# Performance work log

Hardware: AMD Instinct MI355X
Metric: run time of the kernel (lower is better)

Reference implementation:

```python
"""Hybrid chunk-causal streaming-encoder trunk, DEPTH consecutive residual layers.

Inputs : x (BATCH, SEQ, D_MODEL) float32 plus all learned parameters (per-layer stacks).
Output : (BATCH, SEQ, D_MODEL), the residual stream after DEPTH layers, with the meta tokens dropped.

The 16 learned meta tokens are prepended, so the working length is L = N_META + SEQ.
Even layers: pre-RMSNorm -> ONE combined input projection whose columns are split between
  [RG-LRU recurrent branch | RG-LRU GeLU gate | FoX q | FoX k | FoX v | FoX forget logits].
  The head-group outputs are concatenated and passed through ONE output projection. Then pre-RMSNorm -> SwiGLU.
Odd layers : pre-RMSNorm -> multi-scale retention (chunkwise-recurrent form, chunk-causal), then pre-RMSNorm -> SwiGLU.
"""
import jax, jax.numpy as jnp
from jax import lax

D_MODEL = 4096
BATCH = 4
SEQ = 4096
DEPTH = 2

CHUNK = 64
N_META = 16
Q_BLOCK = 128
RMS_EPS = 1e-6

LRU_WIDTH = D_MODEL // 2
LRU_BLOCKS = 16
LRU_BLOCK_DIM = LRU_WIDTH // LRU_BLOCKS
CONV_WIDTH = 4
LRU_C = 8.0
FOX_HEADS = 16
FOX_HEAD_DIM = (D_MODEL // 2) // FOX_HEADS
FOX_WIDTH = FOX_HEADS * FOX_HEAD_DIM
AB_IN = 2 * LRU_WIDTH + 3 * FOX_WIDTH + FOX_HEADS
AB_MIX = LRU_WIDTH + FOX_WIDTH

RET_HEADS = 16
RET_QK_DIM = D_MODEL // RET_HEADS
RET_V_DIM = 2 * D_MODEL // RET_HEADS
RET_QK_WIDTH = RET_HEADS * RET_QK_DIM
RET_V_WIDTH = RET_HEADS * RET_V_DIM
RET_IN = 2 * RET_QK_WIDTH + 2 * RET_V_WIDTH
ROPE_BASE = 10000.0

D_FF = -(-8 * D_MODEL // (3 * 256)) * 256

N_EVEN = (DEPTH + 1) // 2
N_ODD = DEPTH // 2


def rms_norm(x, g):
    xf = x.astype(jnp.float32)
    y = xf * lax.rsqrt(jnp.mean(xf * xf, axis=-1, keepdims=True) + RMS_EPS)
    return (y * g.astype(jnp.float32)).astype(x.dtype)


def swiglu(x, w_gate, w_up, w_down):
    return (jax.nn.silu(x @ w_gate) * (x @ w_up)) @ w_down


def causal_depthwise_conv(x, w, b):
    L = x.shape[1]
    K = w.shape[0]
    xp = jnp.pad(x, ((0, 0), (K - 1, 0), (0, 0)))
    y = b
    for j in range(K):
        y = y + xp[:, j:j + L] * w[j]
    return y


def rg_lru(x, w_a, b_a, w_x, b_x, lam):
    Bsz, L, C = x.shape
    xb = x.reshape(Bsz, L, LRU_BLOCKS, LRU_BLOCK_DIM)
    r = jax.nn.sigmoid(jnp.einsum('blnc,ncd->blnd', xb, w_a).reshape(Bsz, L, C) + b_a)
    i = jax.nn.sigmoid(jnp.einsum('blnc,ncd->blnd', xb, w_x).reshape(Bsz, L, C) + b_x)
    log_a = -LRU_C * jax.nn.softplus(-lam.astype(jnp.float32)) * r.astype(jnp.float32)
    a = jnp.exp(log_a)
    gated_x = jnp.sqrt(-jnp.expm1(2.0 * log_a)) * (i * x).astype(jnp.float32)

    def combine(p, q):
        a1, b1 = p
        a2, b2 = q
        return a1 * a2, a2 * b1 + b2

    _, h = lax.associative_scan(combine, (a, gated_x), axis=1)
    return h.astype(x.dtype)


def forgetting_attention(q, k, v, f_logit):
    Bsz, L, H, Dh = q.shape
    log_f = jax.nn.log_sigmoid(f_logit.astype(jnp.float32))
    cum = jnp.cumsum(log_f, axis=1).transpose(0, 2, 1)
    n_blocks = -(-L // Q_BLOCK)
    pad = n_blocks * Q_BLOCK - L
    qp = jnp.pad(q, ((0, 0), (0, pad), (0, 0), (0, 0)))
    cq = jnp.pad(cum, ((0, 0), (0, 0), (0, pad)))
    scale = Dh ** -0.5
    key_pos = jnp.arange(L)

    def block(i):
        start = i * Q_BLOCK
        qb = lax.dynamic_slice_in_dim(qp, start, Q_BLOCK, axis=1)
        cb = lax.dynamic_slice_in_dim(cq, start, Q_BLOCK, axis=2)
        s = jnp.einsum('bqhd,bkhd->bhqk', qb, k).astype(jnp.float32) * scale
        s = s + cb[..., None] - cum[:, :, None, :]
        qpos = start + jnp.arange(Q_BLOCK)
        s = jnp.where(key_pos[None, :] <= qpos[:, None], s, -jnp.inf)
        p = jax.nn.softmax(s, axis=-1).astype(v.dtype)
        return jnp.einsum('bhqk,bkhd->bqhd', p, v)

    out = lax.map(block, jnp.arange(n_blocks))
    out = out.transpose(1, 0, 2, 3, 4).reshape(Bsz, n_blocks * Q_BLOCK, H, Dh)
    return out[:, :L]


def lru_fox_mixer(h, w_in, b_f, conv_w, conv_b, w_a, b_a, w_x, b_x, lam, q_norm, k_norm, w_out):
    Bsz, L, _ = h.shape
    z = h @ w_in
    cuts = [LRU_WIDTH, 2 * LRU_WIDTH, 2 * LRU_WIDTH + FOX_WIDTH,
            2 * LRU_WIDTH + 2 * FOX_WIDTH, 2 * LRU_WIDTH + 3 * FOX_WIDTH]
    x_lru, gate, q, k, v, f = jnp.split(z, cuts, axis=-1)
    x_lru = causal_depthwise_conv(x_lru, conv_w, conv_b)
    y_lru = rg_lru(x_lru, w_a, b_a, w_x, b_x, lam) * jax.nn.gelu(gate)
    q = rms_norm(q.reshape(Bsz, L, FOX_HEADS, FOX_HEAD_DIM), q_norm)
    k = rms_norm(k.reshape(Bsz, L, FOX_HEADS, FOX_HEAD_DIM), k_norm)
    v = v.reshape(Bsz, L, FOX_HEADS, FOX_HEAD_DIM)
    y_fox = forgetting_attention(q, k, v, f + b_f).reshape(Bsz, L, FOX_WIDTH)
    return jnp.concatenate([y_lru, y_fox.astype(y_lru.dtype)], axis=-1) @ w_out


def rotary(x, pos):
    half = x.shape[-1] // 2
    inv = ROPE_BASE ** (-jnp.arange(half, dtype=jnp.float32) / half)
    ang = pos[:, None].astype(jnp.float32) * inv[None, :]
    cos = jnp.cos(ang)[None, :, None, :]
    sin = jnp.sin(ang)[None, :, None, :]
    xf = x.astype(jnp.float32)
    x1, x2 = xf[..., :half], xf[..., half:]
    return jnp.concatenate([x1 * cos - x2 * sin, x1 * sin + x2 * cos], axis=-1).astype(x.dtype)


def retention_mixer(h, w_in, ret_norm, w_out):
    Bsz, L, _ = h.shape
    z = h @ w_in
    q, k, v, g = jnp.split(z, [RET_QK_WIDTH, 2 * RET_QK_WIDTH, 2 * RET_QK_WIDTH + RET_V_WIDTH], axis=-1)
    pos = jnp.arange(L)
    q = rotary(q.reshape(Bsz, L, RET_HEADS, RET_QK_DIM), pos)
    k = rotary(k.reshape(Bsz, L, RET_HEADS, RET_QK_DIM), pos) * (RET_QK_DIM ** -0.5)
    v = v.reshape(Bsz, L, RET_HEADS, RET_V_DIM)
    lead = (-N_META) % CHUNK
    padw = ((0, 0), (lead, 0), (0, 0), (0, 0))
    Lp = L + lead
    n_chunks = Lp // CHUNK

    def to_chunks(t):
        return jnp.pad(t, padw).reshape(Bsz, n_chunks, CHUNK, RET_HEADS, -1).transpose(1, 0, 3, 2, 4)

    qc, kc, vc = to_chunks(q), to_chunks(k), to_chunks(v)
    log_gamma = jnp.log(1.0 - 2.0 ** (-5.0 - jnp.arange(RET_HEADS, dtype=jnp.float32)))
    idx = jnp.arange(CHUNK, dtype=jnp.float32)
    intra_decay = jnp.exp(log_gamma[:, None, None] * jnp.abs(idx[:, None] - idx[None, :]))
    q_decay = jnp.exp(log_gamma[:, None] * (idx + 1.0))[..., None]
    k_decay = jnp.exp(log_gamma[:, None] * (CHUNK - 1.0 - idx))[..., None]
    chunk_decay = jnp.exp(log_gamma * CHUNK)[:, None, None]

    def step(S, inp):
        qb, kb, vb = inp
        s = jnp.einsum('bhcd,bhmd->bhcm', qb, kb) * intra_decay
        o = jnp.einsum('bhcm,bhme->bhce', s, vb) + jnp.einsum('bhcd,bhde->bhce', qb * q_decay, S)
        S = S * chunk_decay + jnp.einsum('bhmd,bhme->bhde', kb * k_decay, vb)
        return S, o

    S0 = jnp.zeros((Bsz, RET_HEADS, RET_QK_DIM, RET_V_DIM), jnp.float32)
    _, o = lax.scan(step, S0, (qc, kc, vc))
    o = o.transpose(1, 0, 3, 2, 4).reshape(Bsz, Lp, RET_HEADS, RET_V_DIM)[:, lead:]
    o = rms_norm(o, ret_norm.reshape(RET_HEADS, RET_V_DIM)).reshape(Bsz, L, RET_V_WIDTH).astype(h.dtype)
    return (jax.nn.silu(g) * o) @ w_out


def setup_inputs(seed: int = 0) -> dict:
    key = jax.random.key(seed)
    ks = jax.random.split(key, 24)
    f32 = jnp.float32

    def nrm(k, shape, fan_in):
        return jax.random.normal(k, shape, f32) * (fan_in ** -0.5)

    def gain(k, shape):
        return 1.0 + 0.01 * jax.random.normal(k, shape, f32)

    def small(k, shape):
        return 0.01 * jax.random.normal(k, shape, f32)

    a0 = jax.random.uniform(ks[11], (N_EVEN, LRU_WIDTH), f32, 0.9, 0.999)
    p = a0 ** (1.0 / LRU_C)
    lam = jnp.log(p) - jnp.log1p(-p)
    return {
        "x": jax.random.normal(ks[0], (BATCH, SEQ, D_MODEL), f32),
        "meta_tokens": jax.random.normal(ks[1], (N_META, D_MODEL), f32),
        "ab_norm": gain(ks[2], (N_EVEN, D_MODEL)),
        "ab_w_in": nrm(ks[3], (N_EVEN, D_MODEL, AB_IN), D_MODEL),
        "ab_b_f": 2.0 + 0.1 * jax.random.normal(ks[4], (N_EVEN, FOX_HEADS), f32),
        "ab_conv_w": nrm(ks[5], (N_EVEN, CONV_WIDTH, LRU_WIDTH), CONV_WIDTH),
        "ab_conv_b": small(ks[6], (N_EVEN, LRU_WIDTH)),
        "ab_w_a": nrm(ks[7], (N_EVEN, LRU_BLOCKS, LRU_BLOCK_DIM, LRU_BLOCK_DIM), LRU_BLOCK_DIM),
        "ab_b_a": small(ks[8], (N_EVEN, LRU_WIDTH)),
        "ab_w_x": nrm(ks[9], (N_EVEN, LRU_BLOCKS, LRU_BLOCK_DIM, LRU_BLOCK_DIM), LRU_BLOCK_DIM),
        "ab_b_x": small(ks[10], (N_EVEN, LRU_WIDTH)),
        "ab_lambda": lam,
        "ab_q_norm": gain(ks[12], (N_EVEN, FOX_HEAD_DIM)),
        "ab_k_norm": gain(ks[13], (N_EVEN, FOX_HEAD_DIM)),
        "ab_w_out": nrm(ks[14], (N_EVEN, AB_MIX, D_MODEL), AB_MIX),
        "c_norm": gain(ks[15], (N_ODD, D_MODEL)),
        "c_w_in": nrm(ks[16], (N_ODD, D_MODEL, RET_IN), D_MODEL),
        "c_ret_norm": gain(ks[17], (N_ODD, RET_V_WIDTH)),
        "c_w_out": nrm(ks[18], (N_ODD, RET_V_WIDTH, D_MODEL), RET_V_WIDTH),
        "ffn_norm": gain(ks[19], (DEPTH, D_MODEL)),
        "ffn_w_gate": nrm(ks[20], (DEPTH, D_MODEL, D_FF), D_MODEL),
        "ffn_w_up": nrm(ks[21], (DEPTH, D_MODEL, D_FF), D_MODEL),
        "ffn_w_down": nrm(ks[22], (DEPTH, D_FF, D_MODEL), D_FF),
    }


def reference(x, meta_tokens, ab_norm, ab_w_in, ab_b_f, ab_conv_w, ab_conv_b, ab_w_a, ab_b_a,
              ab_w_x, ab_b_x, ab_lambda, ab_q_norm, ab_k_norm, ab_w_out, c_norm, c_w_in,
              c_ret_norm, c_w_out, ffn_norm, ffn_w_gate, ffn_w_up, ffn_w_down):
    Bsz = x.shape[0]
    meta = jnp.broadcast_to(meta_tokens[None].astype(x.dtype), (Bsz, N_META, D_MODEL))
    h = jnp.concatenate([meta, x], axis=1)
    for layer in range(DEPTH):
        j = layer // 2
        if layer % 2 == 0:
            h = h + lru_fox_mixer(rms_norm(h, ab_norm[j]), ab_w_in[j], ab_b_f[j], ab_conv_w[j],
                                  ab_conv_b[j], ab_w_a[j], ab_b_a[j], ab_w_x[j], ab_b_x[j],
                                  ab_lambda[j], ab_q_norm[j], ab_k_norm[j], ab_w_out[j])
        else:
            h = h + retention_mixer(rms_norm(h, c_norm[j]), c_w_in[j], c_ret_norm[j], c_w_out[j])
        h = h + swiglu(rms_norm(h, ffn_norm[layer]), ffn_w_gate[layer], ffn_w_up[layer], ffn_w_down[layer])
    return h[:, N_META:]
```

## Files before the change

kernel.hip:

```cpp
#include <hip/hip_runtime.h>
#include <cstdio>
#include <cstdint>
#ifndef MK_PER_PHASE
#define MK_PER_PHASE 0
#endif
constexpr int DM = 4096, NB = 4, SEQ = 4096, NMETA = 16, LSEQ = NMETA + SEQ;
constexpr int MTOK = NB * SEQ;
constexpr int MMETA = MTOK;
constexpr int MP = 65 * 256;
constexpr int LRU_W = 2048, FOX_H = 16, FOX_D = 128, AB_IN = 10256, AB_Z = 10240;
constexpr int RET_H = 16, RET_QK = 256, RET_V = 512, RET_IN = 24576, RET_VW = 8192;
constexpr int DFF = 11008;
constexpr float RMS_EPS = 1e-6f;
namespace pg8 {
#define PG8_LAS __attribute__((address_space(3)))
typedef unsigned short bf16_t;
typedef short bf16x8 __attribute__((ext_vector_type(8)));
typedef float f32x4 __attribute__((ext_vector_type(4)));
typedef unsigned u32x4 __attribute__((ext_vector_type(4)));
constexpr int BM = 256, BK = 64, HALF = 128, HTB = HALF * BK * 2  , STAGE_BYTES = 8 * HTB, NXCD = 8, WGM = 8;

__host__ __device__ __forceinline__ int lds_byte(int r, int c) { const int st = (r >> 4) * 2 + (c >> 5), rr = r & 15, cc = c & 31, ob = rr * 64 + cc * 2; return st * 1024 + (ob ^ (((ob >> 9) & 1) << 5)); }
__host__ __device__ __forceinline__ void stage_rc(int b, int& R, int& C) { const int st = b / 1024, sb = b % 1024, swz = sb ^ (((sb >> 9) & 1) << 5); R = (st >> 1) * 16 + swz / 64; C = (st & 1) * 32 + (swz % 64) / 2; }
__host__ __device__ __forceinline__ int perm32(int rho) { const int n = rho >> 4, i = rho & 15; return 8 * (i >> 2) + 4 * n + (i & 3); }

struct Unit { int pm, pn; };
struct Gemm { const bf16_t* A; const bf16_t* Bt; int M, N, K; };

struct StaticOrder {
    int nM, nN, nwg, G, c;
    __host__ __device__ void init(int M, int N, int G_, int c_) { nM = M / BM; nN = N / BM; nwg = nM * nN; G = G_; c = c_; }
    __host__ __device__ bool next(int i, Unit& u) const {
        const long L = (long)i * G + c; if (L >= nwg) return false;
        int wgid = (int)L; { const int q = nwg / NXCD, r = nwg % NXCD, xcd = wgid % NXCD, off = wgid / NXCD; wgid = (xcd < r ? xcd * (q + 1) : r * (q + 1) + (xcd - r) * q) + off; }
        const int nig = WGM * nN, gid = wgid / nig, fm = gid * WGM, gsz = (nM - fm) < WGM ? (nM - fm) : WGM;
        u.pm = fm + ((wgid % nig) % gsz); u.pn = (wgid % nig) / gsz; return true;
    }
    __device__ __forceinline__ void a_ready(const Unit&) const {}
    __device__ __forceinline__ void done(const Unit&) const {}
};

__device__ __forceinline__ unsigned cvt_pk_bf16(float lo, float hi) { unsigned r; asm volatile("v_cvt_pk_bf16_f32 %0, %1, %2" : "=v"(r) : "v"(lo), "v"(hi)); return r; }
__device__ __forceinline__ u32x4 pack8(const f32x4 a, const f32x4 b) { u32x4 w; w.x = cvt_pk_bf16(a[0], a[1]); w.y = cvt_pk_bf16(a[2], a[3]); w.z = cvt_pk_bf16(b[0], b[1]); w.w = cvt_pk_bf16(b[2], b[3]); return w; }
__device__ __forceinline__ float row_rstd(const float* ssq, int r) { return 1.0f / sqrtf(ssq[r] * (1.0f / 4096.0f) + RMS_EPS); }

struct EpiIn0 {
    static constexpr bool PERM = true, AFTER_DRAIN = false;
    bf16_t* Z; float* F; const float* ssq;
    __device__ __forceinline__ void operator()(const f32x4 (&acc)[2][2][4][2], const Unit& u, int wr, int wc, int fr, int fq) const {
        const int row0 = u.pm * BM + wr * 64 + fr;
        if (u.pn < 40) {
            const int col0 = u.pn * BM + wc * 32 + 8 * fq;
#pragma unroll
            for (int ai = 0; ai < 2; ++ai)
#pragma unroll
                for (int m = 0; m < 4; ++m) { const int r = row0 + ai * HALF + m * 16; const float rs = row_rstd(ssq, r); bf16_t* rowp = Z + (size_t)r * AB_Z + col0;
#pragma unroll
                    for (int bj = 0; bj < 2; ++bj) *(u32x4*)(rowp + bj * HALF) = pack8(acc[ai][bj][m][0] * rs, acc[ai][bj][m][1] * rs); }
        } else if (wc == 0 && fq < 2) {
#pragma unroll
            for (int ai = 0; ai < 2; ++ai)
#pragma unroll
                for (int m = 0; m < 4; ++m) { const int r = row0 + ai * HALF + m * 16; const float rs = row_rstd(ssq, r); float* fp = F + (size_t)r * 16 + 8 * fq;
                    *(f32x4*)(fp) = acc[ai][0][m][0] * rs; *(f32x4*)(fp + 4) = acc[ai][0][m][1] * rs; }
        }
    }
};
struct EpiRes {
    static constexpr bool PERM = true, AFTER_DRAIN = false;
    float* Htok; float* Hmeta; bf16_t* XB; float* ssq_out;
    __device__ __forceinline__ void operator()(const f32x4 (&acc)[2][2][4][2], const Unit& u, int wr, int wc, int fr, int fq) const {
        const int row0 = u.pm * BM + wr * 64 + fr, col0 = u.pn * BM + wc * 32 + 8 * fq;
        float* H = u.pm < MTOK / BM ? Htok : Hmeta - (size_t)MTOK * DM;
#pragma unroll
        for (int ai = 0; ai < 2; ++ai)
#pragma unroll
            for (int m = 0; m < 4; ++m) { const int r = row0 + ai * HALF + m * 16; float* hp = H + (size_t)r * DM + col0; bf16_t* xp = XB + (size_t)r * DM + col0; float s = 0.f;
#pragma unroll
                for (int bj = 0; bj < 2; ++bj) { const f32x4 v0 = *(const f32x4*)(hp + bj * HALF) + acc[ai][bj][m][0], v1 = *(const f32x4*)(hp + bj * HALF + 4) + acc[ai][bj][m][1];
                    *(f32x4*)(hp + bj * HALF) = v0; *(f32x4*)(hp + bj * HALF + 4) = v1; *(u32x4*)(xp + bj * HALF) = pack8(v0, v1);
                    s += (v0[0] * v0[0] + v0[1] * v0[1]) + (v0[2] * v0[2] + v0[3] * v0[3]) + (v1[0] * v1[0] + v1[1] * v1[1]) + (v1[2] * v1[2] + v1[3] * v1[3]); }
                s += __shfl_xor(s, 16); s += __shfl_xor(s, 32);
                if (fq == 0) atomicAdd(ssq_out + r, s);
                asm volatile("" ::: "memory"); }
    }
};
struct EpiFinal {
    static constexpr bool PERM = true, AFTER_DRAIN = false;
    float* OUT;
    __device__ __forceinline__ void operator()(const f32x4 (&acc)[2][2][4][2], const Unit& u, int wr, int wc, int fr, int fq) const {
        const int row0 = u.pm * BM + wr * 64 + fr, col0 = u.pn * BM + wc * 32 + 8 * fq;
#pragma unroll
        for (int ai = 0; ai < 2; ++ai)
#pragma unroll
            for (int m = 0; m < 4; ++m) { const int r = row0 + ai * HALF + m * 16; float* op = OUT + (size_t)r * DM + col0; const float* hp = op;
#pragma unroll
                for (int bj = 0; bj < 2; ++bj) { const f32x4 v0 = *(const f32x4*)(hp + bj * HALF) + acc[ai][bj][m][0], v1 = *(const f32x4*)(hp + bj * HALF + 4) + acc[ai][bj][m][1];
                    *(f32x4*)(op + bj * HALF) = v0; *(f32x4*)(op + bj * HALF + 4) = v1; }
                asm volatile("" ::: "memory"); }
    }
};
struct EpiGU {
    static constexpr bool PERM = true, AFTER_DRAIN = false;
    bf16_t* HID; const float* ssq;
    __device__ __forceinline__ void operator()(const f32x4 (&acc)[2][2][4][2], const Unit& u, int wr, int wc, int fr, int fq) const {
        const int row0 = u.pm * BM + wr * 64 + fr, col0 = u.pn * HALF + wc * 32 + 8 * fq;
#pragma unroll
        for (int ai = 0; ai < 2; ++ai)
#pragma unroll
            for (int m = 0; m < 4; ++m) { const int r = row0 + ai * HALF + m * 16; const float rs = row_rstd(ssq, r); f32x4 o[2];
#pragma unroll
                for (int n = 0; n < 2; ++n)
#pragma unroll
                    for (int j = 0; j < 4; ++j) { const float g = acc[ai][0][m][n][j] * rs, uu = acc[ai][1][m][n][j] * rs;
                        o[n][j] = g * uu * __builtin_amdgcn_rcpf(1.0f + __expf(-g)); }
                *(u32x4*)(HID + (size_t)r * DFF + col0) = pack8(o[0], o[1]); }
    }
};
struct EpiIn1 {
    static constexpr bool PERM = true, AFTER_DRAIN = false;
    bf16_t* Z; const float* ssq;
    __device__ __forceinline__ void operator()(const f32x4 (&acc)[2][2][4][2], const Unit& u, int wr, int wc, int fr, int fq) const {
        const int row0 = u.pm * BM + wr * 64 + fr, col0 = u.pn * BM + wc * 32 + 8 * fq;
        if (u.pn < 32) {
            const float sc = u.pn < 16 ? 1.0f : 0.0625f;
            float inv[2][4];
#pragma unroll
            for (int n = 0; n < 2; ++n)
#pragma unroll
                for (int j = 0; j < 4; ++j) inv[n][j] = exp2f(-(float)(wc * 32 + 8 * fq + 4 * n + j) * (13.287712379549449f / 128.0f));
#pragma unroll
            for (int ai = 0; ai < 2; ++ai)
#pragma unroll
                for (int m = 0; m < 4; ++m) { const int r = row0 + ai * HALF + m * 16; const float rs = row_rstd(ssq, r) * sc;
                    const float t = (float)(r < MTOK ? NMETA + (r & (SEQ - 1)) : ((r - MTOK) & 15));
                    f32x4 o1[2], o2[2];
#pragma unroll
                    for (int n = 0; n < 2; ++n)
#pragma unroll
                        for (int j = 0; j < 4; ++j) { const float x1 = acc[ai][0][m][n][j] * rs, x2 = acc[ai][1][m][n][j] * rs;
                            const float ang = t * inv[n][j]; float rev = ang * 0.15915494309189535f; rev = rev - floorf(rev);
                            const float c = __builtin_amdgcn_cosf(rev), s = __builtin_amdgcn_sinf(rev);
                            o1[n][j] = x1 * c - x2 * s; o2[n][j] = x1 * s + x2 * c; }
                    bf16_t* rowp = Z + (size_t)r * RET_IN + col0;
                    *(u32x4*)(rowp) = pack8(o1[0], o1[1]); *(u32x4*)(rowp + HALF) = pack8(o2[0], o2[1]); }
        } else {
#pragma unroll
            for (int ai = 0; ai < 2; ++ai)
#pragma unroll
                for (int m = 0; m < 4; ++m) { const int r = row0 + ai * HALF + m * 16; const float rs = row_rstd(ssq, r); bf16_t* rowp = Z + (size_t)r * RET_IN + col0;
#pragma unroll
                    for (int bj = 0; bj < 2; ++bj) *(u32x4*)(rowp + bj * HALF) = pack8(acc[ai][bj][m][0] * rs, acc[ai][bj][m][1] * rs); }
        }
    }
};

template <class Epi, class Sched, bool ALIGN_EPI = false, bool SP2 = false>
__device__ __forceinline__ void gemm_phase(PG8_LAS unsigned char* lds, const Gemm g, const Sched& S, const Epi& E) {
    const int tid = threadIdx.x, wid = __builtin_amdgcn_readfirstlane(tid >> 6), lane = tid & 63, wr = wid >> 2, wc = wid & 3, fr = lane & 15, fq = lane >> 4;
    const int K = g.K, nt = K / BK;
    unsigned voffA[2], voffB[2];
#pragma unroll
    for (int i = 0; i < 2; ++i) { int R, C; stage_rc(tid * 16 + i * 8192, R, C); const int Rb = Epi::PERM ? ((R & ~31) + perm32(R & 31)) : R;
        voffA[i] = (unsigned)(R * K + C) * 2u; voffB[i] = (unsigned)(Rb * K + C) * 2u; }
    const size_t kstep = (size_t)(BK * 2);
    const size_t hstep = (size_t)HALF * K * 2;
    const size_t tstep = 2 * hstep;
    const unsigned ldsw = (unsigned)wid * 1024u;
    const int aoff = lds_byte(wr * 64 + fr, fq * 8), boff = lds_byte(wc * 32 + fr, fq * 8);
#define PG8_SA(b, h) (((b) * 2 + (h)) * HTB)
#define PG8_SB(b, h) ((4 + (b) * 2 + (h)) * HTB)
#define PG8_STAGE(bufoff, gbase, voff) do { _Pragma("unroll") for (int _i = 0; _i < 2; ++_i) \
        __builtin_amdgcn_global_load_lds((const unsigned*)((const char*)(gbase) + (voff)[_i]), (PG8_LAS unsigned*)(lds + (bufoff) + ldsw + _i * 8192), 16, 0, 0); } while (0)
#define PG8_LDA(dst, b, h) do { _Pragma("unroll") for (int m = 0; m < 4; ++m) _Pragma("unroll") for (int k = 0; k < 2; ++k) dst[m][k] = *(const PG8_LAS bf16x8*)(lds + PG8_SA(b, h) + aoff + m * 2048 + k * 1024); } while (0)
#define PG8_LDB(dst, b, h) do { _Pragma("unroll") for (int n = 0; n < 2; ++n) _Pragma("unroll") for (int k = 0; k < 2; ++k) dst[n][k] = *(const PG8_LAS bf16x8*)(lds + PG8_SB(b, h) + boff + n * 2048 + k * 1024); } while (0)
#define PG8_MMA(ai, bj, At, Bt) do { __builtin_amdgcn_s_setprio(1); _Pragma("unroll") for (int m = 0; m < 4; ++m) _Pragma("unroll") for (int n = 0; n < 2; ++n) _Pragma("unroll") for (int k = 0; k < 2; ++k) \
        acc[ai][bj][m][n] = __builtin_amdgcn_mfma_f32_16x16x32_bf16(Bt[n][k], At[m][k], acc[ai][bj][m][n], 0, 0, 0); __builtin_amdgcn_s_setprio(0); } while (0)
#define PG8_WAIT_V(n) asm volatile("s_waitcnt vmcnt(" #n ")" ::: "memory")
#define PG8_WAIT_L(n) asm volatile("s_waitcnt lgkmcnt(" #n ")" ::: "memory")
#define PG8_BAR __builtin_amdgcn_s_barrier()
#define PG8_SCHED __builtin_amdgcn_sched_barrier(0)
    Unit cur, nxt; int ui = 0;
    if (!S.next(0, cur)) return;
    f32x4 acc[2][2][4][2];
#pragma unroll
    for (int a = 0; a < 2; ++a)
#pragma unroll
        for (int b = 0; b < 2; ++b)
#pragma unroll
            for (int m = 0; m < 4; ++m)
#pragma unroll
                for (int n = 0; n < 2; ++n) acc[a][b][m][n] = (f32x4){0.f, 0.f, 0.f, 0.f};
    bf16x8 At[4][2], B0[2][2], B1[2][2];
    const char* cA = (const char*)g.A + (size_t)cur.pm * tstep; const char* cB = (const char*)g.Bt + (size_t)cur.pn * tstep;
    S.a_ready(cur);
    if constexpr (SP2) {
        PG8_STAGE(PG8_SB(0, 0), cB, voffB); PG8_STAGE(PG8_SB(0, 1), cB + hstep, voffB); PG8_STAGE(PG8_SA(0, 0), cA, voffA); PG8_STAGE(PG8_SA(0, 1), cA + hstep, voffA);
        if (wr == 1) PG8_BAR;
        PG8_WAIT_V(2); PG8_BAR;
        PG8_STAGE(PG8_SB(1, 0), cB + kstep, voffB); PG8_STAGE(PG8_SA(1, 0), cA + kstep, voffA); PG8_STAGE(PG8_SB(1, 1), cB + hstep + kstep, voffB);
        PG8_WAIT_V(6); PG8_BAR;
    } else {
        PG8_STAGE(PG8_SB(0, 0), cB, voffB); PG8_STAGE(PG8_SA(0, 0), cA, voffA); PG8_STAGE(PG8_SB(0, 1), cB + hstep, voffB); PG8_STAGE(PG8_SA(0, 1), cA + hstep, voffA);
        if (wr == 1) PG8_BAR;
        PG8_WAIT_V(4); PG8_BAR;
        PG8_STAGE(PG8_SB(1, 0), cB + kstep, voffB); PG8_STAGE(PG8_SA(1, 0), cA + kstep, voffA); PG8_STAGE(PG8_SB(1, 1), cB + hstep + kstep, voffB);
        PG8_WAIT_V(6); PG8_BAR;
    }
    for (;;) {
        const bool has_next = S.next(ui + 1, nxt);
        const char* nA = has_next ? (const char*)g.A + (size_t)nxt.pm * tstep : cA; const char* nB = has_next ? (const char*)g.Bt + (size_t)nxt.pn * tstep : cB;
        for (int t = 0; t < nt; t += 2) {
            const bool last = (t == nt - 2);
            const char* a1 = cA + (size_t)(t + 1) * kstep;
            const char* a2 = last ? nA : cA + (size_t)(t + 2) * kstep; const char* b2 = last ? nB : cB + (size_t)(t + 2) * kstep;
            const char* a3 = a2 + kstep; const char* b3 = b2 + kstep;
            if (last && has_next) S.a_ready(nxt);
            if constexpr (SP2) {
            PG8_LDB(B0, 0, 0); PG8_LDB(B1, 0, 1); PG8_SCHED; PG8_LDA(At, 0, 0); PG8_STAGE(PG8_SA(1, 1), a1 + hstep, voffA);
            PG8_WAIT_V(8); PG8_WAIT_L(0); PG8_BAR; PG8_MMA(0, 0, At, B0); PG8_MMA(0, 1, At, B1); PG8_BAR; PG8_SCHED;
            PG8_LDA(At, 0, 1); PG8_STAGE(PG8_SB(0, 0), b2, voffB); PG8_STAGE(PG8_SB(0, 1), b2 + hstep, voffB); PG8_STAGE(PG8_SA(0, 0), a2, voffA);
            PG8_WAIT_V(8); PG8_WAIT_L(0); PG8_BAR; PG8_MMA(1, 0, At, B0); PG8_MMA(1, 1, At, B1); PG8_BAR; PG8_SCHED;
            PG8_LDB(B0, 1, 0); PG8_LDB(B1, 1, 1); PG8_SCHED; PG8_LDA(At, 1, 0); PG8_STAGE(PG8_SA(0, 1), a2 + hstep, voffA);
            PG8_WAIT_V(8); PG8_WAIT_L(0); PG8_BAR; PG8_MMA(0, 0, At, B0); PG8_MMA(0, 1, At, B1); PG8_BAR; PG8_SCHED;
            PG8_LDA(At, 1, 1); PG8_STAGE(PG8_SB(1, 0), b3, voffB); PG8_STAGE(PG8_SB(1, 1), b3 + hstep, voffB); PG8_STAGE(PG8_SA(1, 0), a3, voffA);
            PG8_WAIT_V(8); PG8_WAIT_L(0); PG8_BAR; PG8_MMA(1, 0, At, B0); PG8_MMA(1, 1, At, B1); PG8_BAR; PG8_SCHED;
            } else {
            PG8_LDB(B0, 0, 0); PG8_SCHED; PG8_LDA(At, 0, 0); PG8_STAGE(PG8_SA(1, 1), a1 + hstep, voffA);
            PG8_WAIT_L(8); PG8_BAR; PG8_WAIT_L(0); PG8_MMA(0, 0, At, B0); PG8_BAR; PG8_SCHED;
            PG8_LDB(B1, 0, 1); PG8_STAGE(PG8_SB(0, 0), b2, voffB);
            PG8_BAR; PG8_WAIT_L(0); PG8_MMA(0, 1, At, B1); PG8_BAR;
            PG8_LDA(At, 0, 1); PG8_STAGE(PG8_SA(0, 0), a2, voffA);
            PG8_BAR; PG8_WAIT_L(0); PG8_MMA(1, 0, At, B0); PG8_BAR; PG8_SCHED;
            PG8_STAGE(PG8_SB(0, 1), b2 + hstep, voffB);
            PG8_WAIT_V(6); PG8_BAR; PG8_MMA(1, 1, At, B1); PG8_BAR;
            PG8_LDB(B0, 1, 0); PG8_SCHED; PG8_LDA(At, 1, 0); PG8_STAGE(PG8_SA(0, 1), a2 + hstep, voffA);
            PG8_WAIT_L(8); PG8_BAR; PG8_WAIT_L(0); PG8_MMA(0, 0, At, B0); PG8_BAR; PG8_SCHED;
            PG8_LDB(B1, 1, 1); PG8_STAGE(PG8_SB(1, 0), b3, voffB);
            PG8_BAR; PG8_WAIT_L(0); PG8_MMA(0, 1, At, B1); PG8_BAR;
            PG8_LDA(At, 1, 1); PG8_STAGE(PG8_SA(1, 0), a3, voffA);
            PG8_BAR; PG8_WAIT_L(0); PG8_MMA(1, 0, At, B0); PG8_BAR; PG8_SCHED;
            PG8_STAGE(PG8_SB(1, 1), b3 + hstep, voffB);
            PG8_WAIT_V(6); PG8_BAR; PG8_MMA(1, 1, At, B1); PG8_BAR;
            }
        }
        if constexpr (ALIGN_EPI) { if (wr == 0) PG8_BAR; }
        if constexpr (!Epi::AFTER_DRAIN) { E(acc, cur, wr, wc, fr, fq); S.done(cur); }
        if (!has_next) break;
#pragma unroll
        for (int a = 0; a < 2; ++a)
#pragma unroll
            for (int b = 0; b < 2; ++b)
#pragma unroll
                for (int m = 0; m < 4; ++m)
#pragma unroll
                    for (int n = 0; n < 2; ++n) acc[a][b][m][n] = (f32x4){0.f, 0.f, 0.f, 0.f};
        cur = nxt; cA = nA; cB = nB; ++ui;
        if constexpr (ALIGN_EPI) { if (wr == 1) PG8_BAR; }
    }
    PG8_WAIT_V(0);
    if constexpr (!ALIGN_EPI) { if (wr == 0) PG8_BAR; }
    PG8_BAR;
    if constexpr (Epi::AFTER_DRAIN) { E.fused(acc, cur, wr, wc, fr, fq, lds, wid, lane); S.done(cur); }
#undef PG8_SA
#undef PG8_SB
#undef PG8_STAGE
#undef PG8_LDA
#undef PG8_LDB
#undef PG8_MMA
#undef PG8_WAIT_V
#undef PG8_WAIT_L
#undef PG8_BAR
#undef PG8_SCHED
}
}

constexpr size_t MiB = 1u << 20;
constexpr size_t WS_CTL = 0, CTL_ZERO_BYTES = 2 * MiB;
constexpr size_t WS_SSQ1 = 64 * 1024, WS_SSQ2 = 192 * 1024, WS_SSQ3 = 320 * 1024, WS_SSQO = 512 * 1024;
constexpr size_t WS_SSQ0 = 2 * MiB;
constexpr size_t WS_FBUF = 2 * MiB + 512 * 1024;
constexpr size_t WS_HMETA = 4 * MiB;
constexpr size_t WS_WIN0 = 8 * MiB, WS_WOUT0 = 90 * MiB, WS_WGU0 = 122 * MiB, WS_WD0 = 294 * MiB, WS_WIN1 = 380 * MiB, WS_WOUT1 = 572 * MiB, WS_WGU1 = 636 * MiB, WS_WD1 = 808 * MiB;
constexpr size_t WS_WAT = 894 * MiB, WS_WXT = WS_WAT + 512 * 1024;
constexpr size_t WS_XB = 896 * MiB, WS_Z = 1026 * MiB, WS_END = 1806 * MiB;
constexpr size_t WS_Y0 = WS_Z + 400 * MiB;
constexpr size_t WS_Y1 = 8 * MiB;
static_assert(WS_SSQO + (size_t)MP * 16 * 4 <= CTL_ZERO_BYTES && WS_FBUF + (size_t)MP * 16 * 4 <= WS_HMETA && WS_HMETA + (size_t)256 * DM * 4 <= WS_WIN0, "ctl map");
static_assert(WS_WIN0 + (size_t)41 * 256 * DM * 2 <= WS_WOUT0 && WS_WGU0 + (size_t)2 * DFF * DM * 2 <= WS_WD0 && WS_WD0 + (size_t)DM * DFF * 2 <= WS_WIN1 && WS_WIN1 + (size_t)RET_IN * DM * 2 <= WS_WOUT1, "weight map");
static_assert(WS_WOUT1 + (size_t)DM * RET_VW * 2 <= WS_WGU1 && WS_WGU1 + (size_t)2 * DFF * DM * 2 <= WS_WD1 && WS_WD1 + (size_t)DM * DFF * 2 <= WS_WAT, "weight map 2");
static_assert(WS_XB + (size_t)MP * DM * 2 <= WS_Z && WS_Z + (size_t)MP * RET_IN * 2 <= WS_END && WS_Z + (size_t)MP * AB_Z * 2 <= WS_Y0 && WS_Z + (size_t)MP * DFF * 2 <= WS_Y0 && WS_Y0 + (size_t)MP * DM * 2 <= WS_END && WS_Y1 + (size_t)MP * RET_VW * 2 <= WS_WD0, "activation map");
constexpr int CW_TMO = 0, CW_Q2 = 64, CW_BAR = 4096;
constexpr int RING_BYTES = 131072;
constexpr int LDS_BYTES = 147456;
constexpr int MISC_OFF = LDS_BYTES - 256;
constexpr int NWAVES = 8, NTHREADS = 512;
constexpr int NPHASES = 12;

#define GAS __attribute__((address_space(1)))
#define LAS __attribute__((address_space(3)))
typedef unsigned short bf16;
typedef unsigned v4u __attribute__((ext_vector_type(4)));
typedef unsigned v2u __attribute__((ext_vector_type(2)));
typedef float f32x4 __attribute__((ext_vector_type(4)));
typedef short bf16x8 __attribute__((ext_vector_type(8)));
typedef short bf16x4 __attribute__((ext_vector_type(4)));
typedef GAS unsigned gu32;
#define RLX_AGENT __ATOMIC_RELAXED, __HIP_MEMORY_SCOPE_AGENT
#define LDS_WAIT() asm volatile("s_waitcnt lgkmcnt(0)" ::: "memory")
#define VM_WAIT() asm volatile("s_waitcnt vmcnt(0)" ::: "memory")
__device__ __forceinline__ unsigned f2bf(float f) { unsigned u = __builtin_bit_cast(unsigned, f); return (u + 0x7fffu + ((u >> 16) & 1u)) >> 16; }
__device__ __forceinline__ unsigned pk2(float lo, float hi) { return pg8::cvt_pk_bf16(lo, hi); }
__device__ __forceinline__ float bflo(unsigned w) { return __builtin_bit_cast(float, w << 16); }
__device__ __forceinline__ float bfhi(unsigned w) { return __builtin_bit_cast(float, w & 0xffff0000u); }
__device__ __forceinline__ float bf2f(unsigned short h) { return __builtin_bit_cast(float, (unsigned)h << 16); }
__device__ __forceinline__ void unpack8(const v4u w, float (&f)[8]) { f[0] = bflo(w.x); f[1] = bfhi(w.x); f[2] = bflo(w.y); f[3] = bfhi(w.y); f[4] = bflo(w.z); f[5] = bfhi(w.z); f[6] = bflo(w.w); f[7] = bfhi(w.w); }
__device__ __forceinline__ v4u pack8f(const float (&f)[8]) { v4u w; w.x = pk2(f[0], f[1]); w.y = pk2(f[2], f[3]); w.z = pk2(f[4], f[5]); w.w = pk2(f[6], f[7]); return w; }
__device__ __forceinline__ int row_of(int b, int t) { return t < NMETA ? MMETA + NMETA * b + t : b * SEQ + (t - NMETA); }
__device__ __forceinline__ f32x4 mfma16(bf16x8 a, bf16x8 b, f32x4 c) { return __builtin_amdgcn_mfma_f32_16x16x32_bf16(a, b, c, 0, 0, 0); }

#define XB_TMO      128
#define XB_XCNT(j)  (256  + 64 * (j))
#define XB_XSUB(j)  (1280 + 64 * (j))
#define XB_XGEN(j)  (2304 + 64 * (j))
#define XB_TOP      3328
#define XB_TOPGEN   3392
#define XCD_BAR_WORDS 3456
#define XB_SPIN_CAP (1u << 22)

__device__ __forceinline__ unsigned xb_ld(unsigned* p)              { return __hip_atomic_load(p, __ATOMIC_RELAXED, __HIP_MEMORY_SCOPE_AGENT); }
__device__ __forceinline__ unsigned xb_add(unsigned* p, unsigned v) { return __hip_atomic_fetch_add(p, v, __ATOMIC_RELAXED, __HIP_MEMORY_SCOPE_AGENT); }
__device__ __forceinline__ unsigned xb_xcc_id() { return (unsigned)__builtin_amdgcn_s_getreg((3 << 11) | 20) & 0xFu; }
#define XB_SPIN(cond, bar) do { unsigned _sp = 0; while (cond) { __builtin_amdgcn_s_sleep(1); \
    if ((++_sp & 255u) == 0u) { if (xb_ld(&(bar)[XB_TMO])) break; if (_sp > XB_SPIN_CAP) { atomicAdd(&(bar)[XB_TMO], 1u); break; } } } } while (0)

struct XcdBarrier {
    unsigned* bar; unsigned x;
    volatile LAS unsigned* st;
};
__device__ __forceinline__ XcdBarrier xcd_barrier_post(unsigned* bar, volatile LAS unsigned* st) {
    XcdBarrier b; b.bar = bar; b.x = xb_xcc_id(); b.st = st;
    if (threadIdx.x == 0) (void)xb_add(&bar[XB_XCNT(b.x)], 1u);
    return b;
}
__device__ __forceinline__ void xcd_barrier_complete(unsigned* bar, unsigned x, unsigned& nloc, unsigned& nx) {
    const unsigned G = gridDim.x * gridDim.y * gridDim.z;
    unsigned sum, cnt, mine, sp = 0u;
    for (;;) {
        sum = 0u; cnt = 0u; mine = 0u;
#pragma unroll
        for (unsigned j = 0; j < 16; ++j) { const unsigned c = xb_ld(&bar[XB_XCNT(j)]); sum += c; cnt += (c > 0u) ? 1u : 0u; mine = (j == x) ? c : mine; }
        if (sum == G) break;
        __builtin_amdgcn_s_sleep(1);
        if ((++sp & 255u) == 0u) { if (xb_ld(&bar[XB_TMO])) break; if (sp > XB_SPIN_CAP) { atomicAdd(&bar[XB_TMO], 1u); break; } }
    }
    nloc = mine > 0u ? mine : 1u; nx = cnt > 0u ? cnt : 1u;
}
__device__ __forceinline__ void xcd_barrier(const XcdBarrier& b) {
    asm volatile("s_waitcnt vmcnt(0)" ::: "memory");
    __syncthreads();
    if (threadIdx.x == 0) {
        unsigned* bar = b.bar;
        __builtin_amdgcn_s_waitcnt(0);
        unsigned nloc = b.st[0], nx = b.st[1];
        if (nloc == 0u) { xcd_barrier_complete(bar, b.x, nloc, nx); b.st[0] = nloc; b.st[1] = nx; }
        const unsigned old = xb_add(&bar[XB_XSUB(b.x)], 1u);
        const unsigned gen = old / nloc;
        if (old + 1u == (gen + 1u) * nloc) {
            __builtin_amdgcn_fence(__ATOMIC_RELEASE, "agent");
            asm volatile("s_waitcnt vmcnt(0)" ::: "memory");
            const unsigned og = xb_add(&bar[XB_TOP], 1u);
            const unsigned tg = og / nx;
            if (og + 1u == (tg + 1u) * nx) xb_add(&bar[XB_TOPGEN], 1u);
            else XB_SPIN(xb_ld(&bar[XB_TOPGEN]) == tg, bar);
            __builtin_amdgcn_fence(__ATOMIC_ACQUIRE, "agent");
            xb_add(&bar[XB_XGEN(b.x)], 1u);
            asm volatile("s_waitcnt vmcnt(0)" ::: "memory");
        } else {
            XB_SPIN(xb_ld(&bar[XB_XGEN(b.x)]) == gen, bar);
            __builtin_amdgcn_fence(__ATOMIC_ACQUIRE, "agent");
            asm volatile("s_waitcnt vmcnt(0)" ::: "memory");
        }
    }
    __syncthreads();
}

struct Args { const float* in[23]; float* out; unsigned char* ws; int ph_lo, ph_hi; };
__device__ __forceinline__ float* h_row(float* out, unsigned char* ws, int r) { return r < MTOK ? out + (size_t)r * DM : (float*)(ws + WS_HMETA) + (size_t)(r - MTOK) * DM; }
struct Frame {
    LAS unsigned char* lds;
    volatile LAS unsigned* MISC;
    unsigned char* ws;
    int tid, lane, wave, G;
};
__device__ __forceinline__ float wave_sum(float v) {
#pragma unroll
    for (int o = 1; o < 64; o <<= 1) v += __shfl_xor(v, o);
    return v;
}

template <int MODE>
__device__ __forceinline__ void p0_transpose_item(const float* W, int K, int N, const float* gain, bf16* WT, LAS float* scr, int item, int lane) {
    const int nblk = (N + 31) / 32, kb = item / nblk, nb = item - kb * nblk, k0 = 64 * kb, n0 = 32 * nb;
    const int nn = n0 + (lane & 31); const bool ok = nn < N;
#pragma unroll 8
    for (int i = 0; i < 32; ++i) { const int kk = 2 * i + (lane >> 5); float v = ok ? W[(size_t)(k0 + kk) * N + nn] : 0.f; if (gain) v *= gain[k0 + kk]; scr[kk * 33 + (lane & 31)] = v; }
    LDS_WAIT(); asm volatile("" ::: "memory");
    const int c = lane & 7;
#pragma unroll
    for (int j = 0; j < 4; ++j) { const int n = (lane >> 3) + 8 * j; const LAS float* s = scr + (8 * c) * 33 + n;
        v4u o; o.x = pk2(s[0 * 33], s[1 * 33]); o.y = pk2(s[2 * 33], s[3 * 33]); o.z = pk2(s[4 * 33], s[5 * 33]); o.w = pk2(s[6 * 33], s[7 * 33]);
        const int ng = n0 + n; const int drow = MODE == 0 ? ng : (MODE == 1 ? 256 * (ng >> 7) + (ng & 127) : 256 * (ng >> 7) + 128 + (ng & 127));
        *(GAS v4u*)(WT + (size_t)drow * K + k0 + 8 * c) = o; }
    LDS_WAIT(); asm volatile("" ::: "memory");
}
__device__ __forceinline__ void p0_row(Frame& F, const float* x, const float* meta, float* out, int r) {
    float* hrow = h_row(out, F.ws, r); bf16* xrow = (bf16*)(F.ws + WS_XB) + (size_t)r * DM;
    const float* src = r < MTOK ? x + (size_t)r * DM : meta + (size_t)((r - MTOK) & 15) * DM;
    const bool pad = r >= MTOK + NB * NMETA;
    float s = 0.f;
#pragma unroll 4
    for (int j = 0; j < 16; ++j) { const int e = (F.lane + 64 * j) * 4;
        f32x4 v = pad ? (f32x4){0.f, 0.f, 0.f, 0.f} : *(const GAS f32x4*)(src + e);
        s += (v.x * v.x + v.y * v.y) + (v.z * v.z + v.w * v.w);
        *(GAS f32x4*)(hrow + e) = v; v2u w; w.x = pk2(v.x, v.y); w.y = pk2(v.z, v.w); *(GAS v2u*)(xrow + e) = w; }
    s = wave_sum(s);
    if (F.lane == 0) ((float*)(F.ws + WS_SSQ0))[r] = s;
}
__device__ __forceinline__ void p0_prologue(Frame& F, const Args& A) {
    LAS float* scr = (LAS float*)(F.lds + F.wave * 16384);
    const int gw = blockIdx.x * NWAVES + F.wave, NGW = F.G * NWAVES;
    unsigned char* ws = F.ws;
    constexpr int I_IN0 = 64 * 321, I_SQ = 64 * 128, I_G = 64 * 344, I_D = 172 * 128, I_IN1 = 64 * 768, I_O1 = 128 * 128, I_BD = 16 * 8;
    constexpr int NITEMS = I_IN0 + I_SQ + 2 * (2 * I_G + I_D) + I_IN1 + I_O1 + 2 * I_BD;
    for (int it = gw; it < NITEMS; it += NGW) {
        int r = it;
        if (r < I_IN0) { p0_transpose_item<0>(A.in[3], DM, AB_IN, A.in[2], (bf16*)(ws + WS_WIN0), scr, r, F.lane); continue; } r -= I_IN0;
        if (r < I_SQ) { p0_transpose_item<0>(A.in[14], DM, DM, nullptr, (bf16*)(ws + WS_WOUT0), scr, r, F.lane); continue; } r -= I_SQ;
        if (r < I_G) { p0_transpose_item<1>(A.in[20], DM, DFF, A.in[19], (bf16*)(ws + WS_WGU0), scr, r, F.lane); continue; } r -= I_G;
        if (r < I_G) { p0_transpose_item<2>(A.in[21], DM, DFF, A.in[19], (bf16*)(ws + WS_WGU0), scr, r, F.lane); continue; } r -= I_G;
        if (r < I_D) { p0_transpose_item<0>(A.in[22], DFF, DM, nullptr, (bf16*)(ws + WS_WD0), scr, r, F.lane); continue; } r -= I_D;
        if (r < I_IN1) { p0_transpose_item<0>(A.in[16], DM, RET_IN, A.in[15], (bf16*)(ws + WS_WIN1), scr, r, F.lane); continue; } r -= I_IN1;
        if (r < I_O1) { p0_transpose_item<0>(A.in[18], RET_VW, DM, nullptr, (bf16*)(ws + WS_WOUT1), scr, r, F.lane); continue; } r -= I_O1;
        if (r < I_G) { p0_transpose_item<1>(A.in[20] + (size_t)DM * DFF, DM, DFF, A.in[19] + DM, (bf16*)(ws + WS_WGU1), scr, r, F.lane); continue; } r -= I_G;
        if (r < I_G) { p0_transpose_item<2>(A.in[21] + (size_t)DM * DFF, DM, DFF, A.in[19] + DM, (bf16*)(ws + WS_WGU1), scr, r, F.lane); continue; } r -= I_G;
        if (r < I_D) { p0_transpose_item<0>(A.in[22] + (size_t)DFF * DM, DFF, DM, nullptr, (bf16*)(ws + WS_WD1), scr, r, F.lane); continue; } r -= I_D;
        if (r < I_BD) { const int blk = r >> 3; p0_transpose_item<0>(A.in[7] + (size_t)blk * 16384, 128, 128, nullptr, (bf16*)(ws + WS_WAT) + (size_t)blk * 16384, scr, r & 7, F.lane); continue; } r -= I_BD;
        { const int blk = r >> 3; p0_transpose_item<0>(A.in[9] + (size_t)blk * 16384, 128, 128, nullptr, (bf16*)(ws + WS_WXT) + (size_t)blk * 16384, scr, r & 7, F.lane); }
    }
    for (int m = gw; m < MP; m += NGW) p0_row(F, A.in[0], A.in[1], A.out, m);
}

__device__ __forceinline__ float sigmoidf_fast(float x) { return __builtin_amdgcn_rcpf(1.0f + __expf(-x)); }
__device__ __forceinline__ float gelu_tanh(float g) { const float z = 0.7978845608028654f * (g + 0.044715f * g * g * g); const float e = __expf(2.0f * z); return 0.5f * g * (2.0f - 2.0f * __builtin_amdgcn_rcpf(e + 1.0f)); }

constexpr int LRU_XA = 0, LRU_XA_STRIDE = 272, LRU_XF = 17408, LRU_XF_STRIDE = 132  , LRU_SA = 51200, LRU_SB = 83968, LRU_CARRY = 116736;
__device__ __forceinline__ void lru_item(Frame& F, const Args& A, int b, int n) {
    const bf16* z0 = (const bf16*)(F.ws + WS_Z); bf16* y0 = (bf16*)(F.ws + WS_Y0);
    const int tid = F.tid, lane = F.lane, w = F.wave, fr = lane & 15, fq = lane >> 4;
    LAS unsigned char* lds = F.lds;
    LAS float* XF = (LAS float*)(lds + LRU_XF); LAS float* SA = (LAS float*)(lds + LRU_SA); LAS float* SB = (LAS float*)(lds + LRU_SB); LAS float* CARRY = (LAS float*)(lds + LRU_CARRY);
    const int c8 = (tid & 15) * 8, r4 = tid >> 4;
    const int ch0 = n * 128 + c8;
    float cw[4][8], cb[8];
#pragma unroll
    for (int e = 0; e < 8; ++e) { cb[e] = A.in[6][ch0 + e];
#pragma unroll
        for (int j = 0; j < 4; ++j) cw[j][e] = A.in[5][j * LRU_W + ch0 + e]; }
    const int dch = n * 128 + 16 * w + fr;
    const float ba = A.in[8][dch], bx = A.in[10][dch];
    const float cneg = -8.0f * log1pf(expf(-A.in[11][dch]));
    bf16x8 bwa[4], bwx[4];
    { const bf16* wat = (const bf16*)(F.ws + WS_WAT) + ((size_t)n * 128 + 16 * w + fr) * 128 + 8 * fq; const bf16* wxt = (const bf16*)(F.ws + WS_WXT) + ((size_t)n * 128 + 16 * w + fr) * 128 + 8 * fq;
#pragma unroll
      for (int ks = 0; ks < 4; ++ks) { bwa[ks] = *(const bf16x8*)(wat + 32 * ks); bwx[ks] = *(const bf16x8*)(wxt + 32 * ks); } }
    if (tid < 128) CARRY[tid] = 0.f;
    for (int tau = 0; tau < 65; ++tau) {
        v4u gv[2];
#pragma unroll
        for (int q = 0; q < 2; ++q) {
            const int rr = r4 + 32 * q, t = 64 * tau + rr - 48;
            float xc[8];
#pragma unroll
            for (int e = 0; e < 8; ++e) xc[e] = cb[e];
            gv[q] = (v4u){0u, 0u, 0u, 0u};
            if (t >= 0) {
                gv[q] = *(const GAS v4u*)(z0 + (size_t)row_of(b, t) * AB_Z + LRU_W + ch0);
#pragma unroll
                for (int j = 0; j < 4; ++j) { const int tj = t - 3 + j;
                    if (tj >= 0) { const v4u xv = *(const GAS v4u*)(z0 + (size_t)row_of(b, tj) * AB_Z + ch0); float xf[8]; unpack8(xv, xf);
#pragma unroll
                        for (int e = 0; e < 8; ++e) xc[e] += cw[j][e] * xf[e]; } }
            }
            *(LAS v4u*)(lds + LRU_XA + rr * LRU_XA_STRIDE + c8 * 2) = pack8f(xc);
            *(LAS f32x4*)(XF + rr * LRU_XF_STRIDE + c8) = (f32x4){xc[0], xc[1], xc[2], xc[3]};
            *(LAS f32x4*)(XF + rr * LRU_XF_STRIDE + c8 + 4) = (f32x4){xc[4], xc[5], xc[6], xc[7]};
        }
        __syncthreads();
        f32x4 accr[4], acci[4];
#pragma unroll
        for (int m = 0; m < 4; ++m) { accr[m] = (f32x4){0.f, 0.f, 0.f, 0.f}; acci[m] = (f32x4){0.f, 0.f, 0.f, 0.f}; }
#pragma unroll
        for (int m = 0; m < 4; ++m)
#pragma unroll
            for (int ks = 0; ks < 4; ++ks) { const bf16x8 a = *(const LAS bf16x8*)(lds + LRU_XA + (16 * m + fr) * LRU_XA_STRIDE + (32 * ks + 8 * fq) * 2);
                accr[m] = mfma16(a, bwa[ks], accr[m]); acci[m] = mfma16(a, bwx[ks], acci[m]); }
#pragma unroll
        for (int m = 0; m < 4; ++m)
#pragma unroll
            for (int g = 0; g < 4; ++g) { const int rr = 16 * m + 4 * fq + g, d = 16 * w + fr;
                const float rg = sigmoidf_fast(accr[m][g] + ba), ig = sigmoidf_fast(acci[m][g] + bx);
                const float la = cneg * rg; const float av = __expf(la); const float mult = sqrtf(fmaxf(1.0f - __expf(2.0f * la), 0.f));
                float bv = mult * (ig * XF[rr * LRU_XF_STRIDE + d]);
                if (tau == 0 && rr < 48) bv = 0.f;
                SA[rr * 128 + d] = av; SB[rr * 128 + d] = bv; }
        __syncthreads();
        if (tid < 128) { float h = CARRY[tid];
#pragma unroll 8
            for (int rr = 0; rr < 64; ++rr) { h = SA[rr * 128 + tid] * h + SB[rr * 128 + tid]; SB[rr * 128 + tid] = h; }
            CARRY[tid] = h; }
        __syncthreads();
#pragma unroll
        for (int q = 0; q < 2; ++q) {
            const int rr = r4 + 32 * q, t = 64 * tau + rr - 48;
            if (t >= 0) { float gf[8], o[8]; unpack8(gv[q], gf);
                const f32x4 h0 = *(const LAS f32x4*)(SB + rr * 128 + c8), h1 = *(const LAS f32x4*)(SB + rr * 128 + c8 + 4);
#pragma unroll
                for (int e = 0; e < 4; ++e) { o[e] = h0[e] * gelu_tanh(gf[e]); o[e + 4] = h1[e] * gelu_tanh(gf[e + 4]); }
                *(GAS v4u*)(y0 + (size_t)row_of(b, t) * DM + ch0) = pack8f(o); }
        }
    }
    __syncthreads();
}

constexpr int AT_KT = 0, AT_KT_STRIDE = 272, AT_VT = 17408, AT_VT_STRIDE = 144, AT_PS = 35840, AT_PS_STRIDE = 144, AT_CUM = 72704, AT_SCAN = 90112;
__device__ __forceinline__ float log_sigmoid(float x) { return fminf(x, 0.f) - log1pf(__expf(-fabsf(x))); }
__device__ __forceinline__ void attn_item(Frame& F, const Args& A, int b, int h, int j) {
    const bf16* z0 = (const bf16*)(F.ws + WS_Z); bf16* y0 = (bf16*)(F.ws + WS_Y0); const float* fbuf = (const float*)(F.ws + WS_FBUF);
    const int tid = F.tid, lane = F.lane, w = F.wave, fr = lane & 15, fq = lane >> 4;
    LAS unsigned char* lds = F.lds;
    LAS float* CUM = (LAS float*)(lds + AT_CUM); LAS float* SCAN = (LAS float*)(lds + AT_SCAN);
    LAS unsigned char* PSw = lds + AT_PS + w * (32 * AT_PS_STRIDE);
    constexpr float LOG2E = 1.4426950408889634f;
    const int nT = NMETA + 256 * j;
    { const float bf_h = A.in[4][h];
      float loc[9]; float run = 0.f;
#pragma unroll
      for (int e = 0; e < 9; ++e) { const int t = 9 * tid + e; float v = 0.f; if (t < nT) v = log_sigmoid(fbuf[(size_t)row_of(b, t) * 16 + h] + bf_h); run += v; loc[e] = run; }
      float inc = run;
#pragma unroll
      for (int o = 1; o < 64; o <<= 1) { const float t = __shfl_up(inc, o); if (lane >= o) inc += t; }
      if (lane == 63) SCAN[w] = inc;
      __syncthreads();
      float off = inc - run;
      for (int k = 0; k < w; ++k) off += SCAN[k];
#pragma unroll
      for (int e = 0; e < 9; ++e) { const int t = 9 * tid + e; if (t < nT) CUM[t + 240] = (off + loc[e]) * LOG2E; }
      if (tid < 240) CUM[tid] = 0.f;
      __syncthreads(); }
    bf16x8 qf[2][4]; float bq[2][4];
    const int ubase = 256 * j + 32 * w;
#pragma unroll
    for (int m = 0; m < 2; ++m) {
        const int u = ubase + 16 * m + fr; const int t = u - 240; const int r = row_of(b, t < 0 ? 0 : t);
        const bf16* qp = z0 + (size_t)r * AB_Z + 4096 + 128 * h + 8 * fq;
        float qv[4][8]; float s = 0.f;
#pragma unroll
        for (int ks = 0; ks < 4; ++ks) { const v4u raw = *(const GAS v4u*)(qp + 32 * ks); unpack8(raw, qv[ks]);
#pragma unroll
            for (int e = 0; e < 8; ++e) s += qv[ks][e] * qv[ks][e]; }
        s += __shfl_xor(s, 16); s += __shfl_xor(s, 32);
        const float rs = (1.0f / sqrtf(s * (1.0f / 128.0f) + RMS_EPS)) * (0.08838834764831845f * LOG2E);
#pragma unroll
        for (int ks = 0; ks < 4; ++ks) { float o[8];
#pragma unroll
            for (int e = 0; e < 8; ++e) o[e] = qv[ks][e] * rs * A.in[12][32 * ks + 8 * fq + e];
            const v4u pk = pack8f(o); qf[m][ks] = __builtin_bit_cast(bf16x8, pk); }
#pragma unroll
        for (int g = 0; g < 4; ++g) bq[m][g] = CUM[ubase + 16 * m + 4 * fq + g];
    }
    f32x4 O[2][8]; float mrow[2][4], lrow[2][4];
#pragma unroll
    for (int m = 0; m < 2; ++m) {
#pragma unroll
        for (int dt = 0; dt < 8; ++dt) O[m][dt] = (f32x4){0.f, 0.f, 0.f, 0.f};
#pragma unroll
        for (int g = 0; g < 4; ++g) { mrow[m][g] = -1e30f; lrow[m][g] = 0.f; } }
    const int imax = 4 * j + 3;
    const int skey = tid >> 3, sdc = (tid & 7) * 16;
    v4u kreg[2], vreg[2];
    { const int t = 64 * 3 + skey - 240; const int r = row_of(b, t < 0 ? 0 : t); const bf16* kp = z0 + (size_t)r * AB_Z + 6144 + 128 * h + sdc; const bf16* vp = z0 + (size_t)r * AB_Z + 8192 + 128 * h + sdc;
      kreg[0] = *(const GAS v4u*)(kp); kreg[1] = *(const GAS v4u*)(kp + 8); vreg[0] = *(const GAS v4u*)(vp); vreg[1] = *(const GAS v4u*)(vp + 8); }
    for (int i = 3; i <= imax; ++i) {
        __syncthreads();
        { float kv[16]; { float a8[8], b8[8]; unpack8(kreg[0], a8); unpack8(kreg[1], b8);
#pragma unroll
            for (int e = 0; e < 8; ++e) { kv[e] = a8[e]; kv[8 + e] = b8[e]; } }
          float s = 0.f;
#pragma unroll
          for (int e = 0; e < 16; ++e) s += kv[e] * kv[e];
          s += __shfl_xor(s, 1); s += __shfl_xor(s, 2); s += __shfl_xor(s, 4);
          const float rs = 1.0f / sqrtf(s * (1.0f / 128.0f) + RMS_EPS);
          float o0[8], o1[8];
          { const f32x4 g0 = *(const GAS f32x4*)(A.in[13] + sdc), g1 = *(const GAS f32x4*)(A.in[13] + sdc + 4), g2 = *(const GAS f32x4*)(A.in[13] + sdc + 8), g3 = *(const GAS f32x4*)(A.in[13] + sdc + 12);
#pragma unroll
          for (int e = 0; e < 4; ++e) { o0[e] = kv[e] * rs * g0[e]; o0[4 + e] = kv[4 + e] * rs * g1[e]; o1[e] = kv[8 + e] * rs * g2[e]; o1[4 + e] = kv[12 + e] * rs * g3[e]; } }
          *(LAS v4u*)(lds + AT_KT + skey * AT_KT_STRIDE + sdc * 2) = pack8f(o0);
          *(LAS v4u*)(lds + AT_KT + skey * AT_KT_STRIDE + sdc * 2 + 16) = pack8f(o1);
          const unsigned vw[8] = {vreg[0].x, vreg[0].y, vreg[0].z, vreg[0].w, vreg[1].x, vreg[1].y, vreg[1].z, vreg[1].w};
#pragma unroll
          for (int e = 0; e < 8; ++e) { *(LAS unsigned short*)(lds + AT_VT + (sdc + 2 * e) * AT_VT_STRIDE + skey * 2) = (unsigned short)(vw[e] & 0xffffu);
              *(LAS unsigned short*)(lds + AT_VT + (sdc + 2 * e + 1) * AT_VT_STRIDE + skey * 2) = (unsigned short)(vw[e] >> 16); } }
        __syncthreads();
        if (i < imax) { const int t = 64 * (i + 1) + skey - 240; const int r = row_of(b, t); const bf16* kp = z0 + (size_t)r * AB_Z + 6144 + 128 * h + sdc; const bf16* vp = z0 + (size_t)r * AB_Z + 8192 + 128 * h + sdc;
            kreg[0] = *(const GAS v4u*)(kp); kreg[1] = *(const GAS v4u*)(kp + 8); vreg[0] = *(const GAS v4u*)(vp); vreg[1] = *(const GAS v4u*)(vp + 8); }
        if (64 * i <= ubase + 31) {
            f32x4 S[2][4];
#pragma unroll
            for (int m = 0; m < 2; ++m)
#pragma unroll
                for (int nt = 0; nt < 4; ++nt) S[m][nt] = (f32x4){0.f, 0.f, 0.f, 0.f};
#pragma unroll
            for (int nt = 0; nt < 4; ++nt)
#pragma unroll
                for (int ks = 0; ks < 4; ++ks) { const bf16x8 kf = *(const LAS bf16x8*)(lds + AT_KT + (16 * nt + fr) * AT_KT_STRIDE + (32 * ks + 8 * fq) * 2);
                    S[0][nt] = mfma16(qf[0][ks], kf, S[0][nt]); S[1][nt] = mfma16(qf[1][ks], kf, S[1][nt]); }
            float bk[4];
#pragma unroll
            for (int nt = 0; nt < 4; ++nt) bk[nt] = CUM[64 * i + 16 * nt + fr];
            const bool need_mask = (i == 3) || (64 * i + 63 > ubase);
            float alpha[2][4];
#pragma unroll
            for (int m = 0; m < 2; ++m)
#pragma unroll
                for (int g = 0; g < 4; ++g) {
                    const int uq = ubase + 16 * m + 4 * fq + g;
                    float mx = -__builtin_inff();
#pragma unroll
                    for (int nt = 0; nt < 4; ++nt) { float sv = S[m][nt][g] + (bq[m][g] - bk[nt]);
                        if (need_mask) { const int uk = 64 * i + 16 * nt + fr; if (uk > uq || uk < 240) sv = -__builtin_inff(); }
                        S[m][nt][g] = sv; mx = fmaxf(mx, sv); }
                    mx = fmaxf(mx, __shfl_xor(mx, 1)); mx = fmaxf(mx, __shfl_xor(mx, 2)); mx = fmaxf(mx, __shfl_xor(mx, 4)); mx = fmaxf(mx, __shfl_xor(mx, 8));
                    const float mn = fmaxf(mrow[m][g], mx);
                    alpha[m][g] = __builtin_amdgcn_exp2f(mrow[m][g] - mn); mrow[m][g] = mn;
                    float ps = 0.f;
#pragma unroll
                    for (int nt = 0; nt < 4; ++nt) { const float p = __builtin_amdgcn_exp2f(S[m][nt][g] - mn); ps += p;
                        *(LAS unsigned short*)(PSw + (16 * m + 4 * fq + g) * AT_PS_STRIDE + (16 * nt + fr) * 2) = (unsigned short)(pk2(p, 0.f) & 0xffffu); }
                    lrow[m][g] = lrow[m][g] * alpha[m][g] + ps;
                }
#pragma unroll
            for (int m = 0; m < 2; ++m)
#pragma unroll
                for (int dt = 0; dt < 8; ++dt)
#pragma unroll
                    for (int g = 0; g < 4; ++g) O[m][dt][g] *= alpha[m][g];
            LDS_WAIT();
            bf16x8 pf[2][2];
#pragma unroll
            for (int m = 0; m < 2; ++m)
#pragma unroll
                for (int k2 = 0; k2 < 2; ++k2) pf[m][k2] = *(const LAS bf16x8*)(PSw + (16 * m + fr) * AT_PS_STRIDE + (32 * k2 + 8 * fq) * 2);
#pragma unroll
            for (int dt = 0; dt < 8; ++dt)
#pragma unroll
                for (int k2 = 0; k2 < 2; ++k2) { const bf16x8 vf = *(const LAS bf16x8*)(lds + AT_VT + (16 * dt + fr) * AT_VT_STRIDE + (32 * k2 + 8 * fq) * 2);
                    O[0][dt] = mfma16(pf[0][k2], vf, O[0][dt]); O[1][dt] = mfma16(pf[1][k2], vf, O[1][dt]); }
        }
    }
#pragma unroll
    for (int m = 0; m < 2; ++m)
#pragma unroll
        for (int g = 0; g < 4; ++g) {
            float l = lrow[m][g]; l += __shfl_xor(l, 1); l += __shfl_xor(l, 2); l += __shfl_xor(l, 4); l += __shfl_xor(l, 8);
            const int t = ubase + 16 * m + 4 * fq + g - 240;
            if (t >= 0) { const float il = 1.0f / l; bf16* op = y0 + (size_t)row_of(b, t) * DM + LRU_W + 128 * h + fr;
#pragma unroll
                for (int dt = 0; dt < 8; ++dt) op[16 * dt] = (bf16)(pk2(O[m][dt][g] * il, 0.f) & 0xffffu); }
        }
    __syncthreads();
}

__device__ __forceinline__ int p2_fetch(Frame& F, gu32* qctr) {
    if (F.tid == 0) F.MISC[0] = __hip_atomic_fetch_add(qctr, 1u, RLX_AGENT);
    __syncthreads();
    const int item = (int)F.MISC[0];
    __syncthreads();
    return item;
}
__device__ __forceinline__ void p2_mixer0(Frame& F, const Args& A) {
    gu32* qctr = (gu32*)(F.ws + WS_CTL) + CW_Q2;
    constexpr int N_LRU = NB * 16, N_ATT = NB * FOX_H * 17;
    int item = p2_fetch(F, qctr);
    while (item < N_LRU) { lru_item(F, A, item >> 4, item & 15); item = p2_fetch(F, qctr); }
    while (item < N_LRU + N_ATT) { const int a = item - N_LRU; const int j = 16 - a / 64, bh = a % 64; attn_item(F, A, bh >> 4, bh & 15, j); item = p2_fetch(F, qctr); }
}

constexpr int RT_QS = 0, RT_QS_STRIDE = 528, RT_KN = 33792, RT_KT = 67584, RT_T_STRIDE = 144, RT_VT = 104448, RT_SS = 122880;
static_assert(RT_SS + 64 * RT_T_STRIDE <= MISC_OFF, "retention LDS map");
__device__ __forceinline__ int ret_row(int b, int c, int idx) { return c == 0 ? (idx < 48 ? -1 : MMETA + NMETA * b + (idx - 48)) : b * SEQ + 64 * (c - 1) + idx; }
__device__ __forceinline__ void ret_item(Frame& F, const Args& A, int b, int h, int es) {
    const bf16* z1 = (const bf16*)(F.ws + WS_Z); bf16* ob = (bf16*)(F.ws + WS_Y1); float* ssqo = (float*)(F.ws + WS_SSQO);
    const int tid = F.tid, lane = F.lane, w = F.wave, fr = lane & 15, fq = lane >> 4;
    LAS unsigned char* lds = F.lds;
    const float lg = log1pf(-exp2f(-5.0f - (float)h)) * 1.4426950408889634f;
    const float cdec = exp2f(lg * 64.0f);
    f32x4 Sacc[16];
#pragma unroll
    for (int dt = 0; dt < 16; ++dt) Sacc[dt] = (f32x4){0.f, 0.f, 0.f, 0.f};
    const int qrow = tid >> 5, qd = (tid & 31) * 8;
    const int vrow = tid >> 4, ve = (tid & 15) * 8;
    v4u qreg[4], kreg[4], vreg[2];
    const size_t qcol = (size_t)h * RET_QK + qd, kcol = 4096 + (size_t)h * RET_QK + qd, vcol = 8192 + (size_t)h * RET_V + 128 * es + ve;
#define RT_PREFETCH(c) do { \
        _Pragma("unroll") for (int k = 0; k < 4; ++k) { const int r = ret_row(b, (c), qrow + 16 * k); \
            if (r >= 0) { qreg[k] = *(const GAS v4u*)(z1 + (size_t)r * RET_IN + qcol); kreg[k] = *(const GAS v4u*)(z1 + (size_t)r * RET_IN + kcol); } \
            else { qreg[k] = (v4u){0u, 0u, 0u, 0u}; kreg[k] = (v4u){0u, 0u, 0u, 0u}; } } \
        _Pragma("unroll") for (int k = 0; k < 2; ++k) { const int r = ret_row(b, (c), vrow + 32 * k); \
            if (r >= 0) vreg[k] = *(const GAS v4u*)(z1 + (size_t)r * RET_IN + vcol); else vreg[k] = (v4u){0u, 0u, 0u, 0u}; } } while (0)
    RT_PREFETCH(0);
    for (int c = 0; c < 65; ++c) {
        __syncthreads();
#pragma unroll
        for (int k = 0; k < 4; ++k) { const int m = qrow + 16 * k;
            *(LAS v4u*)(lds + RT_QS + m * RT_QS_STRIDE + qd * 2) = qreg[k];
            *(LAS v4u*)(lds + RT_KN + m * RT_QS_STRIDE + qd * 2) = kreg[k];
            float kf[8]; unpack8(kreg[k], kf); const float kd = exp2f(lg * (float)(63 - m));
#pragma unroll
            for (int e = 0; e < 8; e += 2) { const unsigned pk = pk2(kf[e] * kd, kf[e + 1] * kd);
                *(LAS unsigned short*)(lds + RT_KT + (qd + e) * RT_T_STRIDE + m * 2) = (unsigned short)(pk & 0xffffu);
                *(LAS unsigned short*)(lds + RT_KT + (qd + e + 1) * RT_T_STRIDE + m * 2) = (unsigned short)(pk >> 16); } }
#pragma unroll
        for (int k = 0; k < 2; ++k) { const int m = vrow + 32 * k; const unsigned vw[4] = {vreg[k].x, vreg[k].y, vreg[k].z, vreg[k].w};
#pragma unroll
            for (int e = 0; e < 4; ++e) { *(LAS unsigned short*)(lds + RT_VT + (ve + 2 * e) * RT_T_STRIDE + m * 2) = (unsigned short)(vw[e] & 0xffffu);
                *(LAS unsigned short*)(lds + RT_VT + (ve + 2 * e + 1) * RT_T_STRIDE + m * 2) = (unsigned short)(vw[e] >> 16); } }
        __syncthreads();
        if (c < 64) RT_PREFETCH(c + 1);
        { const int it = w >> 1, mt0 = 2 * (w & 1);
          f32x4 sacc[2] = {(f32x4){0.f, 0.f, 0.f, 0.f}, (f32x4){0.f, 0.f, 0.f, 0.f}};
#pragma unroll
          for (int ks = 0; ks < 8; ++ks) { const bf16x8 a = *(const LAS bf16x8*)(lds + RT_QS + (16 * it + fr) * RT_QS_STRIDE + (32 * ks + 8 * fq) * 2);
#pragma unroll
              for (int q = 0; q < 2; ++q) { const bf16x8 kb = *(const LAS bf16x8*)(lds + RT_KN + (16 * (mt0 + q) + fr) * RT_QS_STRIDE + (32 * ks + 8 * fq) * 2); sacc[q] = mfma16(a, kb, sacc[q]); } }
#pragma unroll
          for (int q = 0; q < 2; ++q)
#pragma unroll
              for (int g = 0; g < 4; ++g) { const int i = 16 * it + 4 * fq + g, m = 16 * (mt0 + q) + fr; const int dd = i > m ? i - m : m - i;
                  const float sv = sacc[q][g] * exp2f(lg * (float)dd);
                  *(LAS unsigned short*)(lds + RT_SS + i * RT_T_STRIDE + m * 2) = (unsigned short)(pk2(sv, 0.f) & 0xffffu); } }
        __syncthreads();
        f32x4 acc[4];
#pragma unroll
        for (int mi = 0; mi < 4; ++mi) acc[mi] = (f32x4){0.f, 0.f, 0.f, 0.f};
#pragma unroll
        for (int kk = 0; kk < 8; ++kk) {
            v4u bw; bw.x = pk2(Sacc[2 * kk][0], Sacc[2 * kk][1]); bw.y = pk2(Sacc[2 * kk][2], Sacc[2 * kk][3]); bw.z = pk2(Sacc[2 * kk + 1][0], Sacc[2 * kk + 1][1]); bw.w = pk2(Sacc[2 * kk + 1][2], Sacc[2 * kk + 1][3]);
            const bf16x8 bfrag = __builtin_bit_cast(bf16x8, bw);
#pragma unroll
            for (int mi = 0; mi < 4; ++mi) { const LAS unsigned char* qp = lds + RT_QS + (16 * mi + fr) * RT_QS_STRIDE + (32 * kk + 4 * fq) * 2;
                const v2u lo = *(const LAS v2u*)(qp), hi = *(const LAS v2u*)(qp + 32);
                v4u aw; aw.x = lo.x; aw.y = lo.y; aw.z = hi.x; aw.w = hi.y;
                acc[mi] = mfma16(__builtin_bit_cast(bf16x8, aw), bfrag, acc[mi]); } }
#pragma unroll
        for (int mi = 0; mi < 4; ++mi)
#pragma unroll
            for (int g = 0; g < 4; ++g) acc[mi][g] *= exp2f(lg * (float)(16 * mi + 4 * fq + g + 1));
        bf16x8 vf[2];
#pragma unroll
        for (int k2 = 0; k2 < 2; ++k2) vf[k2] = *(const LAS bf16x8*)(lds + RT_VT + (16 * w + fr) * RT_T_STRIDE + (32 * k2 + 8 * fq) * 2);
#pragma unroll
        for (int mi = 0; mi < 4; ++mi)
#pragma unroll
            for (int k2 = 0; k2 < 2; ++k2) { const bf16x8 a = *(const LAS bf16x8*)(lds + RT_SS + (16 * mi + fr) * RT_T_STRIDE + (32 * k2 + 8 * fq) * 2); acc[mi] = mfma16(a, vf[k2], acc[mi]); }
        if (c > 0) {
#pragma unroll
            for (int mi = 0; mi < 4; ++mi)
#pragma unroll
                for (int g = 0; g < 4; ++g) { const int r = b * SEQ + 64 * (c - 1) + 16 * mi + 4 * fq + g; const float v = acc[mi][g];
                    ob[(size_t)r * RET_VW + h * RET_V + 128 * es + 16 * w + fr] = (bf16)(pk2(v, 0.f) & 0xffffu);
                    float sq = v * v; sq += __shfl_xor(sq, 1); sq += __shfl_xor(sq, 2); sq += __shfl_xor(sq, 4); sq += __shfl_xor(sq, 8);
                    if (fr == 0) atomicAdd(ssqo + (size_t)r * 16 + h, sq); }
        }
#pragma unroll
        for (int dt = 0; dt < 16; ++dt) { Sacc[dt] *= cdec;
#pragma unroll
            for (int k2 = 0; k2 < 2; ++k2) { const bf16x8 a = *(const LAS bf16x8*)(lds + RT_KT + (16 * dt + fr) * RT_T_STRIDE + (32 * k2 + 8 * fq) * 2); Sacc[dt] = mfma16(a, vf[k2], Sacc[dt]); } }
    }
#undef RT_PREFETCH
    __syncthreads();
}
__device__ __forceinline__ void p7_retention(Frame& F, const Args& A) {
    for (int item = blockIdx.x; item < NB * RET_H * 4; item += F.G) ret_item(F, A, item >> 6, (item >> 2) & 15, item & 3);
}
__device__ __forceinline__ void p8_gate(Frame& F, const Args& A) {
    const bf16* z1 = (const bf16*)(F.ws + WS_Z); bf16* ob = (bf16*)(F.ws + WS_Y1); const float* ssqo = (const float*)(F.ws + WS_SSQO); const float* gain = A.in[17];
    const size_t total = (size_t)MTOK * (RET_VW / 8), stride = (size_t)F.G * NTHREADS;
    for (size_t idx = (size_t)blockIdx.x * NTHREADS + F.tid; idx < total; idx += stride) {
        const int r = (int)(idx >> 10), c = (int)(idx & 1023) * 8, hd = c >> 9;
        const v4u gw = *(const GAS v4u*)(z1 + (size_t)r * RET_IN + 16384 + c); const v4u ow = *(const GAS v4u*)(ob + (size_t)r * RET_VW + c);
        const f32x4 g0 = *(const GAS f32x4*)(gain + c), g1 = *(const GAS f32x4*)(gain + c + 4);
        const float rs = 1.0f / sqrtf(ssqo[(size_t)r * 16 + hd] * (1.0f / 512.0f) + RMS_EPS);
        float gf[8], of[8], y[8]; unpack8(gw, gf); unpack8(ow, of);
#pragma unroll
        for (int e = 0; e < 8; ++e) { const float gn = e < 4 ? g0[e] : g1[e - 4]; y[e] = gf[e] * sigmoidf_fast(gf[e]) * (of[e] * rs * gn); }
        *(GAS v4u*)(ob + (size_t)r * RET_VW + c) = pack8f(y);
    }
}

__global__ void __launch_bounds__(NTHREADS, 2) hybrid_fwd(Args args) {
    extern __shared__ __attribute__((aligned(16))) unsigned char lds_raw[];
    Frame F;
    F.lds = (LAS unsigned char*)lds_raw;
    F.MISC = (volatile LAS unsigned*)(F.lds + MISC_OFF);
    F.tid = threadIdx.x; F.lane = F.tid & 63; F.wave = __builtin_amdgcn_readfirstlane(F.tid >> 6);
    F.G = gridDim.x; F.ws = args.ws;
    if (F.tid < 64) F.MISC[F.tid] = 0u;
    __syncthreads();
    unsigned* ctl = (unsigned*)(F.ws + WS_CTL);
#if !MK_PER_PHASE
    const XcdBarrier bar = xcd_barrier_post(ctl + CW_BAR, F.MISC + 8);
#define GRID_BAR() xcd_barrier(bar)
#else
#define GRID_BAR() do { } while (0)
#endif
    const int lo = args.ph_lo, hi = args.ph_hi;
#ifndef PHASE_MASK
#define PHASE_MASK 0xFFF
#endif
#define IN(k) ((((PHASE_MASK) >> (k)) & 1) && lo <= (k) && (k) < hi)
#define BOTH(k) (IN(k) && IN((k) + 1))
    unsigned char* ws = F.ws;
    bf16* XB = (bf16*)(ws + WS_XB); float* Htok = args.out; float* Hmeta = (float*)(ws + WS_HMETA); bf16* Z = (bf16*)(ws + WS_Z); bf16* Y0 = (bf16*)(ws + WS_Y0); bf16* Y1 = (bf16*)(ws + WS_Y1);
    float* SSQ0 = (float*)(ws + WS_SSQ0); float* SSQ1 = (float*)(ws + WS_SSQ1); float* SSQ2 = (float*)(ws + WS_SSQ2); float* SSQ3 = (float*)(ws + WS_SSQ3);
    const int c = (int)blockIdx.x;

    if (IN(0)) { p0_prologue(F, args); if (BOTH(0)) GRID_BAR(); }
    if (IN(1)) {
        pg8::Gemm g{XB, (const bf16*)(ws + WS_WIN0), MP, 41 * 256, DM}; pg8::StaticOrder S; S.init(MP, 41 * 256, F.G, c);
        pg8::EpiIn0 E{Z, (float*)(ws + WS_FBUF), SSQ0};
        pg8::gemm_phase<pg8::EpiIn0, pg8::StaticOrder, true, true>(F.lds, g, S, E);
        if (BOTH(1)) GRID_BAR();
    }
    if (IN(2)) { p2_mixer0(F, args); if (BOTH(2)) GRID_BAR(); }
    if (IN(3)) {
        pg8::Gemm g{Y0, (const bf16*)(ws + WS_WOUT0), MP, DM, DM}; pg8::StaticOrder S; S.init(MP, DM, F.G, c);
        pg8::EpiRes E{Htok, Hmeta, XB, SSQ1};
        pg8::gemm_phase<pg8::EpiRes, pg8::StaticOrder, true, true>(F.lds, g, S, E);
        if (BOTH(3)) GRID_BAR();
    }
    if (IN(4)) {
        pg8::Gemm g{XB, (const bf16*)(ws + WS_WGU0), MP, 2 * DFF, DM}; pg8::StaticOrder S; S.init(MP, 2 * DFF, F.G, c);
        pg8::EpiGU E{Z, SSQ1};
        pg8::gemm_phase<pg8::EpiGU, pg8::StaticOrder, true, true>(F.lds, g, S, E);
        if (BOTH(4)) GRID_BAR();
    }
    if (IN(5)) {
        pg8::Gemm g{Z, (const bf16*)(ws + WS_WD0), MP, DM, DFF}; pg8::StaticOrder S; S.init(MP, DM, F.G, c);
        pg8::EpiRes E{Htok, Hmeta, XB, SSQ2};
        pg8::gemm_phase<pg8::EpiRes, pg8::StaticOrder, true, true>(F.lds, g, S, E);
        if (BOTH(5)) GRID_BAR();
    }
    if (IN(6)) {
        pg8::Gemm g{XB, (const bf16*)(ws + WS_WIN1), MP, RET_IN, DM}; pg8::StaticOrder S; S.init(MP, RET_IN, F.G, c);
        pg8::EpiIn1 E{Z, SSQ2};
        pg8::gemm_phase<pg8::EpiIn1, pg8::StaticOrder, true, true>(F.lds, g, S, E);
        if (BOTH(6)) GRID_BAR();
    }
    if (IN(7)) { p7_retention(F, args); if (BOTH(7)) GRID_BAR(); }
    if (IN(8)) { p8_gate(F, args); if (BOTH(8)) GRID_BAR(); }
    if (IN(9)) {
        pg8::Gemm g{Y1, (const bf16*)(ws + WS_WOUT1), MTOK, DM, RET_VW}; pg8::StaticOrder S; S.init(MTOK, DM, F.G, c);
        pg8::EpiRes E{Htok, Hmeta, XB, SSQ3};
        pg8::gemm_phase<pg8::EpiRes, pg8::StaticOrder, true, true>(F.lds, g, S, E);
        if (BOTH(9)) GRID_BAR();
    }
    if (IN(10)) {
        pg8::Gemm g{XB, (const bf16*)(ws + WS_WGU1), MTOK, 2 * DFF, DM}; pg8::StaticOrder S; S.init(MTOK, 2 * DFF, F.G, c);
        pg8::EpiGU E{Z, SSQ3};
        pg8::gemm_phase<pg8::EpiGU, pg8::StaticOrder, true, true>(F.lds, g, S, E);
        if (BOTH(10)) GRID_BAR();
    }
    if (IN(11)) {
        pg8::Gemm g{Z, (const bf16*)(ws + WS_WD1), MTOK, DM, DFF}; pg8::StaticOrder S; S.init(MTOK, DM, F.G, c);
        pg8::EpiFinal E{args.out};
        pg8::gemm_phase<pg8::EpiFinal, pg8::StaticOrder, true, true>(F.lds, g, S, E);
    }
#undef IN
#undef BOTH
}

extern "C" void kernel_launch(void* const* d_in, const int* in_sizes, int n_in, void* d_out, int out_size, void* d_ws, size_t ws_size, hipStream_t stream) {
    static int grid = 0;
    if (grid == 0) {
        if (n_in != 23 || in_sizes[0] != MTOK * DM || out_size != MTOK * DM || ws_size < WS_END) { fprintf(stderr, "kernel_launch: unexpected shapes (n_in %d, in0 %d, out %d, ws %zu < %zu); nothing launched\n", n_in, n_in > 0 ? in_sizes[0] : -1, out_size, ws_size, (size_t)WS_END); grid = -1; return; }
        int dev = 0, cus = 0, per_cu = 0;
        if (hipGetDevice(&dev) != hipSuccess || hipDeviceGetAttribute(&cus, hipDeviceAttributeMultiprocessorCount, dev) != hipSuccess) { fprintf(stderr, "kernel_launch: device query failed\n"); grid = -1; return; }
        if (hipFuncSetAttribute((const void*)hybrid_fwd, hipFuncAttributeMaxDynamicSharedMemorySize, LDS_BYTES) != hipSuccess) { fprintf(stderr, "kernel_launch: hipFuncSetAttribute failed\n"); grid = -1; return; }
        if (hipOccupancyMaxActiveBlocksPerMultiprocessor(&per_cu, (const void*)hybrid_fwd, NTHREADS, LDS_BYTES) != hipSuccess || per_cu < 1) { fprintf(stderr, "kernel_launch: occupancy query reports %d workgroups per CU\n", per_cu); }
        (void)hipGetLastError();
        grid = cus;
    }
    if (grid < 0) return;
    if (hipMemsetAsync((char*)d_ws + WS_CTL, 0, CTL_ZERO_BYTES, stream) != hipSuccess) { fprintf(stderr, "kernel_launch: memset failed\n"); return; }
    Args a{};
    for (int i = 0; i < 23; ++i) a.in[i] = (const float*)d_in[i];
    a.out = (float*)d_out; a.ws = (unsigned char*)d_ws;
#if MK_PER_PHASE
    for (int p = 0; p < NPHASES; ++p) { a.ph_lo = p; a.ph_hi = p + 1; hipLaunchKernelGGL(hybrid_fwd, dim3(grid), dim3(NTHREADS), LDS_BYTES, stream, a); }
#else
    a.ph_lo = 0; a.ph_hi = NPHASES;
    hipLaunchKernelGGL(hybrid_fwd, dim3(grid), dim3(NTHREADS), LDS_BYTES, stream, a);
#endif
    const hipError_t le = hipPeekAtLastError();
    if (le != hipSuccess) fprintf(stderr, "kernel_launch: launch failed: %s\n", hipGetErrorName(le));
}
```

Measured before the change: 16.29 ms.

## Split-K the meta-token row tile in residual GEMMs and vectorize weight transpose

```diff
diff --git a/kernel.hip b/kernel.hip
--- a/kernel.hip
+++ b/kernel.hip
@@ -24,22 +24,39 @@
 __host__ __device__ __forceinline__ void stage_rc(int b, int& R, int& C) { const int st = b / 1024, sb = b % 1024, swz = sb ^ (((sb >> 9) & 1) << 5); R = (st >> 1) * 16 + swz / 64; C = (st & 1) * 32 + (swz % 64) / 2; }
 __host__ __device__ __forceinline__ int perm32(int rho) { const int n = rho >> 4, i = rho & 15; return 8 * (i >> 2) + 4 * n + (i & 3); }
 
-struct Unit { int pm, pn; };
+struct Unit { int pm, pn, kb, kn; };
 struct Gemm { const bf16_t* A; const bf16_t* Bt; int M, N, K; };
 
 struct StaticOrder {
-    int nM, nN, nwg, G, c;
-    __host__ __device__ void init(int M, int N, int G_, int c_) { nM = M / BM; nN = N / BM; nwg = nM * nN; G = G_; c = c_; }
+    int nM, nN, nwg, G, c, ntk;
+    __host__ __device__ void init(int M, int N, int K, int G_, int c_) { nM = M / BM; nN = N / BM; nwg = nM * nN; G = G_; c = c_; ntk = K / BK; }
     __host__ __device__ bool next(int i, Unit& u) const {
         const long L = (long)i * G + c; if (L >= nwg) return false;
         int wgid = (int)L; { const int q = nwg / NXCD, r = nwg % NXCD, xcd = wgid % NXCD, off = wgid / NXCD; wgid = (xcd < r ? xcd * (q + 1) : r * (q + 1) + (xcd - r) * q) + off; }
         const int nig = WGM * nN, gid = wgid / nig, fm = gid * WGM, gsz = (nM - fm) < WGM ? (nM - fm) : WGM;
-        u.pm = fm + ((wgid % nig) % gsz); u.pn = (wgid % nig) / gsz; return true;
+        u.pm = fm + ((wgid % nig) % gsz); u.pn = (wgid % nig) / gsz; u.kb = 0; u.kn = ntk; return true;
     }
     __device__ __forceinline__ void a_ready(const Unit&) const {}
     __device__ __forceinline__ void done(const Unit&) const {}
 };
 
+struct SplitMetaOrder : StaticOrder {
+    int nreg, nsplit; unsigned* ticket; volatile PG8_LAS unsigned* flag;
+    __device__ void init2(int N, int K, int G_, int c_, unsigned* ticket_, volatile PG8_LAS unsigned* flag_) { init(64 * BM, N, K, G_, c_); nreg = nwg; nsplit = 16; ticket = ticket_; flag = flag_; }
+    __device__ bool next(int i, Unit& u) const {
+        const long L = (long)i * G + c;
+        if (L < nreg) return StaticOrder::next(i, u);
+        const int x = (int)(L - nreg); if (x >= nsplit * nN) return false;
+        const int s = x % nsplit; u.pm = 64; u.pn = x / nsplit;
+        const int base = (ntk / 2) / nsplit, rem = (ntk / 2) % nsplit;
+        u.kb = 2 * (s * base + (s < rem ? s : rem)); u.kn = 2 * (base + (s < rem ? 1 : 0)); return true;
+    }
+    __device__ __forceinline__ void a_ready(const Unit&) const {}
+    __device__ __forceinline__ void done(const Unit& u) const {
+        if (u.pm == 64) { asm volatile("s_waitcnt vmcnt(0)" ::: "memory");
+            if ((threadIdx.x & 63) == 0) { const unsigned old = __hip_atomic_fetch_add(ticket, 1u, __ATOMIC_RELAXED, __HIP_MEMORY_SCOPE_AGENT); if (old + 1u == (unsigned)(nsplit * nN * 8)) flag[0] = 1u; } }
+    }
+};
 __device__ __forceinline__ unsigned cvt_pk_bf16(float lo, float hi) { unsigned r; asm volatile("v_cvt_pk_bf16_f32 %0, %1, %2" : "=v"(r) : "v"(lo), "v"(hi)); return r; }
 __device__ __forceinline__ u32x4 pack8(const f32x4 a, const f32x4 b) { u32x4 w; w.x = cvt_pk_bf16(a[0], a[1]); w.y = cvt_pk_bf16(a[2], a[3]); w.z = cvt_pk_bf16(b[0], b[1]); w.w = cvt_pk_bf16(b[2], b[3]); return w; }
 __device__ __forceinline__ float row_rstd(const float* ssq, int r) { return 1.0f / sqrtf(ssq[r] * (1.0f / 4096.0f) + RMS_EPS); }
@@ -68,9 +85,20 @@
 };
 struct EpiRes {
     static constexpr bool PERM = true, AFTER_DRAIN = false;
-    float* Htok; float* Hmeta; bf16_t* XB; float* ssq_out;
+    float* Htok; float* Hmeta; bf16_t* XB; float* ssq_out; int K_TILES;
     __device__ __forceinline__ void operator()(const f32x4 (&acc)[2][2][4][2], const Unit& u, int wr, int wc, int fr, int fq) const {
         const int row0 = u.pm * BM + wr * 64 + fr, col0 = u.pn * BM + wc * 32 + 8 * fq;
+        if (u.pm == MTOK / BM && u.kn != K_TILES) {
+            if (wr == 0) {
+#pragma unroll
+                for (int m = 0; m < 4; ++m) { float* hp = Hmeta + (size_t)(m * 16 + fr) * DM + col0;
+#pragma unroll
+                    for (int bj = 0; bj < 2; ++bj)
+#pragma unroll
+                        for (int n = 0; n < 2; ++n)
+#pragma unroll
+                            for (int j = 0; j < 4; ++j) atomicAdd(hp + bj * HALF + 4 * n + j, acc[0][bj][m][n][j]); } }
+            return; }
         float* H = u.pm < MTOK / BM ? Htok : Hmeta - (size_t)MTOK * DM;
 #pragma unroll
         for (int ai = 0; ai < 2; ++ai)
@@ -158,7 +186,7 @@
 template <class Epi, class Sched, bool ALIGN_EPI = false, bool SP2 = false>
 __device__ __forceinline__ void gemm_phase(PG8_LAS unsigned char* lds, const Gemm g, const Sched& S, const Epi& E) {
     const int tid = threadIdx.x, wid = __builtin_amdgcn_readfirstlane(tid >> 6), lane = tid & 63, wr = wid >> 2, wc = wid & 3, fr = lane & 15, fq = lane >> 4;
-    const int K = g.K, nt = K / BK;
+    const int K = g.K; int nt;
     unsigned voffA[2], voffB[2];
 #pragma unroll
     for (int i = 0; i < 2; ++i) { int R, C; stage_rc(tid * 16 + i * 8192, R, C); const int Rb = Epi::PERM ? ((R & ~31) + perm32(R & 31)) : R;
@@ -182,6 +210,7 @@
 #define PG8_SCHED __builtin_amdgcn_sched_barrier(0)
     Unit cur, nxt; int ui = 0;
     if (!S.next(0, cur)) return;
+    nt = cur.kn;
     f32x4 acc[2][2][4][2];
 #pragma unroll
     for (int a = 0; a < 2; ++a)
@@ -192,7 +221,7 @@
 #pragma unroll
                 for (int n = 0; n < 2; ++n) acc[a][b][m][n] = (f32x4){0.f, 0.f, 0.f, 0.f};
     bf16x8 At[4][2], B0[2][2], B1[2][2];
-    const char* cA = (const char*)g.A + (size_t)cur.pm * tstep; const char* cB = (const char*)g.Bt + (size_t)cur.pn * tstep;
+    const char* cA = (const char*)g.A + (size_t)cur.pm * tstep + (size_t)cur.kb * kstep; const char* cB = (const char*)g.Bt + (size_t)cur.pn * tstep + (size_t)cur.kb * kstep;
     S.a_ready(cur);
     if constexpr (SP2) {
         PG8_STAGE(PG8_SB(0, 0), cB, voffB); PG8_STAGE(PG8_SB(0, 1), cB + hstep, voffB); PG8_STAGE(PG8_SA(0, 0), cA, voffA); PG8_STAGE(PG8_SA(0, 1), cA + hstep, voffA);
@@ -209,7 +238,7 @@
     }
     for (;;) {
         const bool has_next = S.next(ui + 1, nxt);
-        const char* nA = has_next ? (const char*)g.A + (size_t)nxt.pm * tstep : cA; const char* nB = has_next ? (const char*)g.Bt + (size_t)nxt.pn * tstep : cB;
+        const char* nA = has_next ? (const char*)g.A + (size_t)nxt.pm * tstep + (size_t)nxt.kb * kstep : cA; const char* nB = has_next ? (const char*)g.Bt + (size_t)nxt.pn * tstep + (size_t)nxt.kb * kstep : cB;
         for (int t = 0; t < nt; t += 2) {
             const bool last = (t == nt - 2);
             const char* a1 = cA + (size_t)(t + 1) * kstep;
@@ -255,7 +284,7 @@
                 for (int m = 0; m < 4; ++m)
 #pragma unroll
                     for (int n = 0; n < 2; ++n) acc[a][b][m][n] = (f32x4){0.f, 0.f, 0.f, 0.f};
-        cur = nxt; cA = nA; cB = nB; ++ui;
+        cur = nxt; cA = nA; cB = nB; ++ui; nt = cur.kn;
         if constexpr (ALIGN_EPI) { if (wr == 1) PG8_BAR; }
     }
     PG8_WAIT_V(0);
@@ -290,7 +319,7 @@
 static_assert(WS_WIN0 + (size_t)41 * 256 * DM * 2 <= WS_WOUT0 && WS_WGU0 + (size_t)2 * DFF * DM * 2 <= WS_WD0 && WS_WD0 + (size_t)DM * DFF * 2 <= WS_WIN1 && WS_WIN1 + (size_t)RET_IN * DM * 2 <= WS_WOUT1, "weight map");
 static_assert(WS_WOUT1 + (size_t)DM * RET_VW * 2 <= WS_WGU1 && WS_WGU1 + (size_t)2 * DFF * DM * 2 <= WS_WD1 && WS_WD1 + (size_t)DM * DFF * 2 <= WS_WAT, "weight map 2");
 static_assert(WS_XB + (size_t)MP * DM * 2 <= WS_Z && WS_Z + (size_t)MP * RET_IN * 2 <= WS_END && WS_Z + (size_t)MP * AB_Z * 2 <= WS_Y0 && WS_Z + (size_t)MP * DFF * 2 <= WS_Y0 && WS_Y0 + (size_t)MP * DM * 2 <= WS_END && WS_Y1 + (size_t)MP * RET_VW * 2 <= WS_WD0, "activation map");
-constexpr int CW_TMO = 0, CW_Q2 = 64, CW_BAR = 4096;
+constexpr int CW_TMO = 0, CW_Q2 = 64, CW_TK3 = 256, CW_TK5 = 320, CW_BAR = 4096;
 constexpr int RING_BYTES = 131072;
 constexpr int LDS_BYTES = 147456;
 constexpr int MISC_OFF = LDS_BYTES - 256;
@@ -399,20 +428,26 @@
     return v;
 }
 
-template <int MODE>
-__device__ __forceinline__ void p0_transpose_item(const float* W, int K, int N, const float* gain, bf16* WT, LAS float* scr, int item, int lane) {
-    const int nblk = (N + 31) / 32, kb = item / nblk, nb = item - kb * nblk, k0 = 64 * kb, n0 = 32 * nb;
-    const int nn = n0 + (lane & 31); const bool ok = nn < N;
-#pragma unroll 8
-    for (int i = 0; i < 32; ++i) { const int kk = 2 * i + (lane >> 5); float v = ok ? W[(size_t)(k0 + kk) * N + nn] : 0.f; if (gain) v *= gain[k0 + kk]; scr[kk * 33 + (lane & 31)] = v; }
-    LDS_WAIT(); asm volatile("" ::: "memory");
-    const int c = lane & 7;
-#pragma unroll
-    for (int j = 0; j < 4; ++j) { const int n = (lane >> 3) + 8 * j; const LAS float* s = scr + (8 * c) * 33 + n;
-        v4u o; o.x = pk2(s[0 * 33], s[1 * 33]); o.y = pk2(s[2 * 33], s[3 * 33]); o.z = pk2(s[4 * 33], s[5 * 33]); o.w = pk2(s[6 * 33], s[7 * 33]);
-        const int ng = n0 + n; const int drow = MODE == 0 ? ng : (MODE == 1 ? 256 * (ng >> 7) + (ng & 127) : 256 * (ng >> 7) + 128 + (ng & 127));
-        *(GAS v4u*)(WT + (size_t)drow * K + k0 + 8 * c) = o; }
-    LDS_WAIT(); asm volatile("" ::: "memory");
+template <int MODE, int KC>
+__device__ __forceinline__ void p0_tr(const float* W, int K, int N, const float* gain, bf16* WT, int item, int lane) {
+    const int nnb = (N + 255) / 256, kc = item / nnb, nb = item - kc * nnb, k0 = kc * KC;
+    const int n = nb * 256 + 4 * lane; const bool ok = n < N;
+    const int d0 = MODE == 0 ? n : (MODE == 1 ? 256 * (n >> 7) + (n & 127) : 256 * (n >> 7) + 128 + (n & 127));
+    const float* src = W + (size_t)k0 * N + (ok ? n : 0); bf16* dst = WT + (size_t)d0 * K + k0;
+    f32x4 va[8], vb[8];
+#define P0_LOAD(v, k8) do { _Pragma("unroll") for (int j = 0; j < 8; ++j) v[j] = *(const GAS f32x4*)(src + (size_t)((k8) * 8 + j) * N); } while (0)
+#define P0_STORE(v, k8) do { if (gain) { _Pragma("unroll") for (int j = 0; j < 8; ++j) v[j] *= gain[k0 + (k8) * 8 + j]; } \
+        if (ok) { _Pragma("unroll") for (int c = 0; c < 4; ++c) { v4u o; o.x = pk2(v[0][c], v[1][c]); o.y = pk2(v[2][c], v[3][c]); o.z = pk2(v[4][c], v[5][c]); o.w = pk2(v[6][c], v[7][c]); \
+            *(GAS v4u*)(dst + (size_t)c * K + (k8) * 8) = o; } } } while (0)
+    P0_LOAD(va, 0);
+    for (int k8 = 0; k8 < KC / 8; k8 += 2) {
+        P0_LOAD(vb, k8 + 1);
+        P0_STORE(va, k8);
+        if (k8 + 2 < KC / 8) P0_LOAD(va, k8 + 2);
+        P0_STORE(vb, k8 + 1);
+    }
+#undef P0_LOAD
+#undef P0_STORE
 }
 __device__ __forceinline__ void p0_row(Frame& F, const float* x, const float* meta, float* out, int r) {
     float* hrow = h_row(out, F.ws, r); bf16* xrow = (bf16*)(F.ws + WS_XB) + (size_t)r * DM;
@@ -428,25 +463,25 @@
     if (F.lane == 0) ((float*)(F.ws + WS_SSQ0))[r] = s;
 }
 __device__ __forceinline__ void p0_prologue(Frame& F, const Args& A) {
-    LAS float* scr = (LAS float*)(F.lds + F.wave * 16384);
-    const int gw = blockIdx.x * NWAVES + F.wave, NGW = F.G * NWAVES;
+    const int gw = __builtin_amdgcn_readfirstlane(blockIdx.x * NWAVES + F.wave), NGW = F.G * NWAVES;
     unsigned char* ws = F.ws;
-    constexpr int I_IN0 = 64 * 321, I_SQ = 64 * 128, I_G = 64 * 344, I_D = 172 * 128, I_IN1 = 64 * 768, I_O1 = 128 * 128, I_BD = 16 * 8;
+    constexpr int KC = 128;
+    constexpr int I_IN0 = 41 * (DM / KC), I_SQ = 16 * (DM / KC), I_G = 43 * (DM / KC), I_D = 16 * (DFF / KC), I_IN1 = 96 * (DM / KC), I_O1 = 16 * (RET_VW / KC), I_BD = 16 * 1;
     constexpr int NITEMS = I_IN0 + I_SQ + 2 * (2 * I_G + I_D) + I_IN1 + I_O1 + 2 * I_BD;
     for (int it = gw; it < NITEMS; it += NGW) {
         int r = it;
-        if (r < I_IN0) { p0_transpose_item<0>(A.in[3], DM, AB_IN, A.in[2], (bf16*)(ws + WS_WIN0), scr, r, F.lane); continue; } r -= I_IN0;
-        if (r < I_SQ) { p0_transpose_item<0>(A.in[14], DM, DM, nullptr, (bf16*)(ws + WS_WOUT0), scr, r, F.lane); continue; } r -= I_SQ;
-        if (r < I_G) { p0_transpose_item<1>(A.in[20], DM, DFF, A.in[19], (bf16*)(ws + WS_WGU0), scr, r, F.lane); continue; } r -= I_G;
-        if (r < I_G) { p0_transpose_item<2>(A.in[21], DM, DFF, A.in[19], (bf16*)(ws + WS_WGU0), scr, r, F.lane); continue; } r -= I_G;
-        if (r < I_D) { p0_transpose_item<0>(A.in[22], DFF, DM, nullptr, (bf16*)(ws + WS_WD0), scr, r, F.lane); continue; } r -= I_D;
-        if (r < I_IN1) { p0_transpose_item<0>(A.in[16], DM, RET_IN, A.in[15], (bf16*)(ws + WS_WIN1), scr, r, F.lane); continue; } r -= I_IN1;
-        if (r < I_O1) { p0_transpose_item<0>(A.in[18], RET_VW, DM, nullptr, (bf16*)(ws + WS_WOUT1), scr, r, F.lane); continue; } r -= I_O1;
-        if (r < I_G) { p0_transpose_item<1>(A.in[20] + (size_t)DM * DFF, DM, DFF, A.in[19] + DM, (bf16*)(ws + WS_WGU1), scr, r, F.lane); continue; } r -= I_G;
-        if (r < I_G) { p0_transpose_item<2>(A.in[21] + (size_t)DM * DFF, DM, DFF, A.in[19] + DM, (bf16*)(ws + WS_WGU1), scr, r, F.lane); continue; } r -= I_G;
-        if (r < I_D) { p0_transpose_item<0>(A.in[22] + (size_t)DFF * DM, DFF, DM, nullptr, (bf16*)(ws + WS_WD1), scr, r, F.lane); continue; } r -= I_D;
-        if (r < I_BD) { const int blk = r >> 3; p0_transpose_item<0>(A.in[7] + (size_t)blk * 16384, 128, 128, nullptr, (bf16*)(ws + WS_WAT) + (size_t)blk * 16384, scr, r & 7, F.lane); continue; } r -= I_BD;
-        { const int blk = r >> 3; p0_transpose_item<0>(A.in[9] + (size_t)blk * 16384, 128, 128, nullptr, (bf16*)(ws + WS_WXT) + (size_t)blk * 16384, scr, r & 7, F.lane); }
+        if (r < I_IN0) { p0_tr<0, KC>(A.in[3], DM, AB_IN, A.in[2], (bf16*)(ws + WS_WIN0), r, F.lane); continue; } r -= I_IN0;
+        if (r < I_SQ) { p0_tr<0, KC>(A.in[14], DM, DM, nullptr, (bf16*)(ws + WS_WOUT0), r, F.lane); continue; } r -= I_SQ;
+        if (r < I_G) { p0_tr<1, KC>(A.in[20], DM, DFF, A.in[19], (bf16*)(ws + WS_WGU0), r, F.lane); continue; } r -= I_G;
+        if (r < I_G) { p0_tr<2, KC>(A.in[21], DM, DFF, A.in[19], (bf16*)(ws + WS_WGU0), r, F.lane); continue; } r -= I_G;
+        if (r < I_D) { p0_tr<0, KC>(A.in[22], DFF, DM, nullptr, (bf16*)(ws + WS_WD0), r, F.lane); continue; } r -= I_D;
+        if (r < I_IN1) { p0_tr<0, KC>(A.in[16], DM, RET_IN, A.in[15], (bf16*)(ws + WS_WIN1), r, F.lane); continue; } r -= I_IN1;
+        if (r < I_O1) { p0_tr<0, KC>(A.in[18], RET_VW, DM, nullptr, (bf16*)(ws + WS_WOUT1), r, F.lane); continue; } r -= I_O1;
+        if (r < I_G) { p0_tr<1, KC>(A.in[20] + (size_t)DM * DFF, DM, DFF, A.in[19] + DM, (bf16*)(ws + WS_WGU1), r, F.lane); continue; } r -= I_G;
+        if (r < I_G) { p0_tr<2, KC>(A.in[21] + (size_t)DM * DFF, DM, DFF, A.in[19] + DM, (bf16*)(ws + WS_WGU1), r, F.lane); continue; } r -= I_G;
+        if (r < I_D) { p0_tr<0, KC>(A.in[22] + (size_t)DFF * DM, DFF, DM, nullptr, (bf16*)(ws + WS_WD1), r, F.lane); continue; } r -= I_D;
+        if (r < I_BD) { const int blk = r; p0_tr<0, KC>(A.in[7] + (size_t)blk * 16384, 128, 128, nullptr, (bf16*)(ws + WS_WAT) + (size_t)blk * 16384, 0, F.lane); continue; } r -= I_BD;
+        { const int blk = r; p0_tr<0, KC>(A.in[9] + (size_t)blk * 16384, 128, 128, nullptr, (bf16*)(ws + WS_WXT) + (size_t)blk * 16384, 0, F.lane); }
     }
     for (int m = gw; m < MP; m += NGW) p0_row(F, A.in[0], A.in[1], A.out, m);
 }
@@ -688,8 +723,8 @@
     __syncthreads();
     return item;
 }
-__device__ __forceinline__ void p2_mixer0(Frame& F, const Args& A) {
-    gu32* qctr = (gu32*)(F.ws + WS_CTL) + CW_Q2;
+__device__ __forceinline__ void p2_mixer0(Frame& F, const Args& A, int rep) {
+    gu32* qctr = (gu32*)(F.ws + WS_CTL) + CW_Q2 + 64 * rep;
     constexpr int N_LRU = NB * 16, N_ATT = NB * FOX_H * 17;
     int item = p2_fetch(F, qctr);
     while (item < N_LRU) { lru_item(F, A, item >> 4, item & 15); item = p2_fetch(F, qctr); }
@@ -699,7 +734,7 @@
 constexpr int RT_QS = 0, RT_QS_STRIDE = 528, RT_KN = 33792, RT_KT = 67584, RT_T_STRIDE = 144, RT_VT = 104448, RT_SS = 122880;
 static_assert(RT_SS + 64 * RT_T_STRIDE <= MISC_OFF, "retention LDS map");
 __device__ __forceinline__ int ret_row(int b, int c, int idx) { return c == 0 ? (idx < 48 ? -1 : MMETA + NMETA * b + (idx - 48)) : b * SEQ + 64 * (c - 1) + idx; }
-__device__ __forceinline__ void ret_item(Frame& F, const Args& A, int b, int h, int es) {
+__device__ __forceinline__ void ret_item(Frame& F, const Args& A, int b, int h, int es, bool accum) {
     const bf16* z1 = (const bf16*)(F.ws + WS_Z); bf16* ob = (bf16*)(F.ws + WS_Y1); float* ssqo = (float*)(F.ws + WS_SSQO);
     const int tid = F.tid, lane = F.lane, w = F.wave, fr = lane & 15, fq = lane >> 4;
     LAS unsigned char* lds = F.lds;
@@ -780,7 +815,7 @@
                 for (int g = 0; g < 4; ++g) { const int r = b * SEQ + 64 * (c - 1) + 16 * mi + 4 * fq + g; const float v = acc[mi][g];
                     ob[(size_t)r * RET_VW + h * RET_V + 128 * es + 16 * w + fr] = (bf16)(pk2(v, 0.f) & 0xffffu);
                     float sq = v * v; sq += __shfl_xor(sq, 1); sq += __shfl_xor(sq, 2); sq += __shfl_xor(sq, 4); sq += __shfl_xor(sq, 8);
-                    if (fr == 0) atomicAdd(ssqo + (size_t)r * 16 + h, sq); }
+                    if (fr == 0 && accum) atomicAdd(ssqo + (size_t)r * 16 + h, sq); }
         }
 #pragma unroll
         for (int dt = 0; dt < 16; ++dt) { Sacc[dt] *= cdec;
@@ -790,8 +825,8 @@
 #undef RT_PREFETCH
     __syncthreads();
 }
-__device__ __forceinline__ void p7_retention(Frame& F, const Args& A) {
-    for (int item = blockIdx.x; item < NB * RET_H * 4; item += F.G) ret_item(F, A, item >> 6, (item >> 2) & 15, item & 3);
+__device__ __forceinline__ void p7_retention(Frame& F, const Args& A, bool accum) {
+    for (int item = blockIdx.x; item < NB * RET_H * 4; item += F.G) ret_item(F, A, item >> 6, (item >> 2) & 15, item & 3, accum);
 }
 __device__ __forceinline__ void p8_gate(Frame& F, const Args& A) {
     const bf16* z1 = (const bf16*)(F.ws + WS_Z); bf16* ob = (bf16*)(F.ws + WS_Y1); const float* ssqo = (const float*)(F.ws + WS_SSQO); const float* gain = A.in[17];
@@ -806,6 +841,23 @@
         for (int e = 0; e < 8; ++e) { const float gn = e < 4 ? g0[e] : g1[e - 4]; y[e] = gf[e] * sigmoidf_fast(gf[e]) * (of[e] * rs * gn); }
         *(GAS v4u*)(ob + (size_t)r * RET_VW + c) = pack8f(y);
     }
+}
+
+
+__device__ __forceinline__ void meta_fixup(Frame& F, const float* Hmeta, bf16* XB, float* ssq) {
+    __syncthreads();
+    if (F.MISC[4] != 0u) {
+        __builtin_amdgcn_fence(__ATOMIC_ACQUIRE, "agent"); asm volatile("s_waitcnt vmcnt(0)" ::: "memory");
+        for (int row = F.wave; row < NB * NMETA; row += NWAVES) { const float* hrow = Hmeta + (size_t)row * DM; bf16* xrow = XB + (size_t)(MTOK + row) * DM; float s = 0.f;
+#pragma unroll 4
+            for (int j = 0; j < 16; ++j) { const int e = (F.lane + 64 * j) * 4; const f32x4 v = *(const GAS f32x4*)(hrow + e);
+                s += (v.x * v.x + v.y * v.y) + (v.z * v.z + v.w * v.w); v2u w; w.x = pk2(v.x, v.y); w.y = pk2(v.z, v.w); *(GAS v2u*)(xrow + e) = w; }
+            s = wave_sum(s);
+            if (F.lane == 0) ssq[MTOK + row] = s; }
+        __syncthreads();
+        if (F.tid == 0) F.MISC[4] = 0u;
+    }
+    __syncthreads();
 }
 
 __global__ void __launch_bounds__(NTHREADS, 2) hybrid_fwd(Args args) {
@@ -830,59 +882,65 @@
 #endif
 #define IN(k) ((((PHASE_MASK) >> (k)) & 1) && lo <= (k) && (k) < hi)
 #define BOTH(k) (IN(k) && IN((k) + 1))
+#ifndef REPEAT_MASK
+#define REPEAT_MASK 0
+#endif
+#define REPS(k) (1 + (((REPEAT_MASK) >> (k)) & 1))
     unsigned char* ws = F.ws;
     bf16* XB = (bf16*)(ws + WS_XB); float* Htok = args.out; float* Hmeta = (float*)(ws + WS_HMETA); bf16* Z = (bf16*)(ws + WS_Z); bf16* Y0 = (bf16*)(ws + WS_Y0); bf16* Y1 = (bf16*)(ws + WS_Y1);
     float* SSQ0 = (float*)(ws + WS_SSQ0); float* SSQ1 = (float*)(ws + WS_SSQ1); float* SSQ2 = (float*)(ws + WS_SSQ2); float* SSQ3 = (float*)(ws + WS_SSQ3);
     const int c = (int)blockIdx.x;
 
-    if (IN(0)) { p0_prologue(F, args); if (BOTH(0)) GRID_BAR(); }
+    if (IN(0)) { for (int rep = 0; rep < REPS(0); ++rep) p0_prologue(F, args); if (BOTH(0)) GRID_BAR(); }
     if (IN(1)) {
-        pg8::Gemm g{XB, (const bf16*)(ws + WS_WIN0), MP, 41 * 256, DM}; pg8::StaticOrder S; S.init(MP, 41 * 256, F.G, c);
+        pg8::Gemm g{XB, (const bf16*)(ws + WS_WIN0), MP, 41 * 256, DM}; pg8::StaticOrder S; S.init(MP, 41 * 256, DM, F.G, c);
         pg8::EpiIn0 E{Z, (float*)(ws + WS_FBUF), SSQ0};
-        pg8::gemm_phase<pg8::EpiIn0, pg8::StaticOrder, true, true>(F.lds, g, S, E);
+        pg8::gemm_phase<pg8::EpiIn0, pg8::StaticOrder, true, true>(F.lds, g, S, E); if (REPS(1) > 1) { pg8::gemm_phase<pg8::EpiIn0, pg8::StaticOrder, true, true>(F.lds, g, S, E); }
         if (BOTH(1)) GRID_BAR();
     }
-    if (IN(2)) { p2_mixer0(F, args); if (BOTH(2)) GRID_BAR(); }
+    if (IN(2)) { p2_mixer0(F, args, 0); if (REPS(2) > 1) { GRID_BAR(); p2_mixer0(F, args, 1); } if (BOTH(2)) GRID_BAR(); }
     if (IN(3)) {
-        pg8::Gemm g{Y0, (const bf16*)(ws + WS_WOUT0), MP, DM, DM}; pg8::StaticOrder S; S.init(MP, DM, F.G, c);
-        pg8::EpiRes E{Htok, Hmeta, XB, SSQ1};
-        pg8::gemm_phase<pg8::EpiRes, pg8::StaticOrder, true, true>(F.lds, g, S, E);
+        pg8::Gemm g{Y0, (const bf16*)(ws + WS_WOUT0), MP, DM, DM}; pg8::SplitMetaOrder S; S.init2(DM, DM, F.G, c, ctl + CW_TK3, F.MISC + 4);
+        pg8::EpiRes E{Htok, Hmeta, XB, SSQ1, DM / 64};
+        pg8::gemm_phase<pg8::EpiRes, pg8::SplitMetaOrder, true, true>(F.lds, g, S, E);
+        meta_fixup(F, Hmeta, XB, SSQ1);
         if (BOTH(3)) GRID_BAR();
     }
     if (IN(4)) {
-        pg8::Gemm g{XB, (const bf16*)(ws + WS_WGU0), MP, 2 * DFF, DM}; pg8::StaticOrder S; S.init(MP, 2 * DFF, F.G, c);
+        pg8::Gemm g{XB, (const bf16*)(ws + WS_WGU0), MP, 2 * DFF, DM}; pg8::StaticOrder S; S.init(MP, 2 * DFF, DM, F.G, c);
         pg8::EpiGU E{Z, SSQ1};
-        pg8::gemm_phase<pg8::EpiGU, pg8::StaticOrder, true, true>(F.lds, g, S, E);
+        pg8::gemm_phase<pg8::EpiGU, pg8::StaticOrder, true, true>(F.lds, g, S, E); if (REPS(4) > 1) { pg8::gemm_phase<pg8::EpiGU, pg8::StaticOrder, true, true>(F.lds, g, S, E); }
         if (BOTH(4)) GRID_BAR();
     }
     if (IN(5)) {
-        pg8::Gemm g{Z, (const bf16*)(ws + WS_WD0), MP, DM, DFF}; pg8::StaticOrder S; S.init(MP, DM, F.G, c);
-        pg8::EpiRes E{Htok, Hmeta, XB, SSQ2};
-        pg8::gemm_phase<pg8::EpiRes, pg8::StaticOrder, true, true>(F.lds, g, S, E);
+        pg8::Gemm g{Z, (const bf16*)(ws + WS_WD0), MP, DM, DFF}; pg8::SplitMetaOrder S; S.init2(DM, DFF, F.G, c, ctl + CW_TK5, F.MISC + 4);
+        pg8::EpiRes E{Htok, Hmeta, XB, SSQ2, DFF / 64};
+        pg8::gemm_phase<pg8::EpiRes, pg8::SplitMetaOrder, true, true>(F.lds, g, S, E);
+        meta_fixup(F, Hmeta, XB, SSQ2);
         if (BOTH(5)) GRID_BAR();
     }
     if (IN(6)) {
-        pg8::Gemm g{XB, (const bf16*)(ws + WS_WIN1), MP, RET_IN, DM}; pg8::StaticOrder S; S.init(MP, RET_IN, F.G, c);
+        pg8::Gemm g{XB, (const bf16*)(ws + WS_WIN1), MP, RET_IN, DM}; pg8::StaticOrder S; S.init(MP, RET_IN, DM, F.G, c);
         pg8::EpiIn1 E{Z, SSQ2};
-        pg8::gemm_phase<pg8::EpiIn1, pg8::StaticOrder, true, true>(F.lds, g, S, E);
+        pg8::gemm_phase<pg8::EpiIn1, pg8::StaticOrder, true, true>(F.lds, g, S, E); if (REPS(6) > 1) { pg8::gemm_phase<pg8::EpiIn1, pg8::StaticOrder, true, true>(F.lds, g, S, E); }
         if (BOTH(6)) GRID_BAR();
     }
-    if (IN(7)) { p7_retention(F, args); if (BOTH(7)) GRID_BAR(); }
+    if (IN(7)) { p7_retention(F, args, true); if (REPS(7) > 1) p7_retention(F, args, false); if (BOTH(7)) GRID_BAR(); }
     if (IN(8)) { p8_gate(F, args); if (BOTH(8)) GRID_BAR(); }
     if (IN(9)) {
-        pg8::Gemm g{Y1, (const bf16*)(ws + WS_WOUT1), MTOK, DM, RET_VW}; pg8::StaticOrder S; S.init(MTOK, DM, F.G, c);
-        pg8::EpiRes E{Htok, Hmeta, XB, SSQ3};
+        pg8::Gemm g{Y1, (const bf16*)(ws + WS_WOUT1), MTOK, DM, RET_VW}; pg8::StaticOrder S; S.init(MTOK, DM, RET_VW, F.G, c);
+        pg8::EpiRes E{Htok, Hmeta, XB, SSQ3, RET_VW / 64};
         pg8::gemm_phase<pg8::EpiRes, pg8::StaticOrder, true, true>(F.lds, g, S, E);
         if (BOTH(9)) GRID_BAR();
     }
     if (IN(10)) {
-        pg8::Gemm g{XB, (const bf16*)(ws + WS_WGU1), MTOK, 2 * DFF, DM}; pg8::StaticOrder S; S.init(MTOK, 2 * DFF, F.G, c);
+        pg8::Gemm g{XB, (const bf16*)(ws + WS_WGU1), MTOK, 2 * DFF, DM}; pg8::StaticOrder S; S.init(MTOK, 2 * DFF, DM, F.G, c);
         pg8::EpiGU E{Z, SSQ3};
-        pg8::gemm_phase<pg8::EpiGU, pg8::StaticOrder, true, true>(F.lds, g, S, E);
+        pg8::gemm_phase<pg8::EpiGU, pg8::StaticOrder, true, true>(F.lds, g, S, E); if (REPS(10) > 1) { pg8::gemm_phase<pg8::EpiGU, pg8::StaticOrder, true, true>(F.lds, g, S, E); }
         if (BOTH(10)) GRID_BAR();
     }
     if (IN(11)) {
-        pg8::Gemm g{Z, (const bf16*)(ws + WS_WD1), MTOK, DM, DFF}; pg8::StaticOrder S; S.init(MTOK, DM, F.G, c);
+        pg8::Gemm g{Z, (const bf16*)(ws + WS_WD1), MTOK, DM, DFF}; pg8::StaticOrder S; S.init(MTOK, DM, DFF, F.G, c);
         pg8::EpiFinal E{args.out};
         pg8::gemm_phase<pg8::EpiFinal, pg8::StaticOrder, true, true>(F.lds, g, S, E);
     }
```

Result: faster. 15.47 ms (-5.0%).
